# Kernel tuning notes

Measured on AMD Instinct MI355X. Metric: run time of the kernel, lower is better.

The kernel has to match this reference:

```python
"""Hybrid bidirectional encoder trunk: DEPTH=2 layers applied to two request groups with the same weights.

Inputs:
  x_prompt (BATCH, SEQ, D_MODEL), x_sample (DEC_BATCH, DEC_SEQ, D_MODEL)
  c_prompt (BATCH, D_MODEL), c_sample (DEC_BATCH, D_MODEL)  per-sequence conditioning vectors
  per-layer weights stacked on a leading DEPTH axis
Outputs:
  (y_prompt (BATCH, SEQ, D_MODEL), y_sample (DEC_BATCH, DEC_SEQ, D_MODEL))

Each layer: half-step SwiGLU FFN -> parallel head-group token mixing
(Fourier | bidirectional chunked GLA | bidirectional RG-LRU | Conformer conv module)
-> half-step SwiGLU FFN. Every sub-layer is wrapped in sandwich RMSNorm with
adaLN shift / scale / gate computed from c.
"""
import jax
import jax.numpy as jnp
from jax import lax

D_MODEL = 2048
BATCH = 1
SEQ = 8192
DEPTH = 2
DEC_BATCH = 4
DEC_SEQ = 8192

MIX_WIDTH = D_MODEL
GROUP_WIDTH = MIX_WIDTH // 4
FNET_GROUPS = 4
FNET_GROUP_DIM = GROUP_WIDTH // FNET_GROUPS
GLA_HEADS = 4
GLA_DK = GROUP_WIDTH // (2 * GLA_HEADS)
GLA_DV = GROUP_WIDTH // GLA_HEADS
GLA_RANK = 16
GLA_TAU = 16.0
GLA_CHUNK = 64
LRU_WIDTH = GROUP_WIDTH
LRU_BLOCKS = 8
LRU_BLOCK_DIM = LRU_WIDTH // LRU_BLOCKS
LRU_C = 8.0
LRU_TAPS = 4
CONF_WIDTH = GROUP_WIDTH
CONF_TAPS = 31
D_FF = 5632
N_SUB = 3
EPS = 1e-6
MIX_IN_SIZES = (GROUP_WIDTH, GLA_HEADS * GLA_DK, GLA_HEADS * GLA_DK, GLA_HEADS * GLA_DV, GLA_HEADS * GLA_DV, 2 * GLA_RANK, LRU_WIDTH, LRU_WIDTH, 2 * CONF_WIDTH)
MIX_IN_WIDTH = sum(MIX_IN_SIZES)


def rms_norm(x, g):
    xf = x.astype(jnp.float32)
    y = xf * lax.rsqrt(jnp.mean(xf * xf, axis=-1, keepdims=True) + EPS)
    return (y * g.astype(jnp.float32)).astype(x.dtype)


def layer_norm(x, g, b):
    xf = x.astype(jnp.float32)
    xc = xf - jnp.mean(xf, axis=-1, keepdims=True)
    y = xc * lax.rsqrt(jnp.mean(xc * xc, axis=-1, keepdims=True) + EPS)
    return (y * g.astype(jnp.float32) + b.astype(jnp.float32)).astype(x.dtype)


def depthwise_conv(x, w, pad_left, pad_right):
    return lax.conv_general_dilated(
        x, w[:, None, :].astype(x.dtype), window_strides=(1,),
        padding=[(pad_left, pad_right)],
        dimension_numbers=('NWC', 'WIO', 'NWC'),
        feature_group_count=x.shape[-1])


def swiglu(h, w_in, w_out):
    up, gate = jnp.split(h @ w_in, 2, axis=-1)
    return (jax.nn.silu(gate) * up) @ w_out


def flip(t):
    return jnp.flip(t, axis=1)


def fourier_mix(u):
    B, S, _ = u.shape
    uf = u.astype(jnp.float32).reshape(B, S, FNET_GROUPS, FNET_GROUP_DIM)
    y = jnp.fft.fft2(uf, axes=(1, 3), norm='ortho').real
    return y.reshape(B, S, GROUP_WIDTH).astype(u.dtype)


def gla_scan(q, k, v, log_a):
    B, S, H, DK = q.shape
    DV = v.shape[-1]
    n = S // GLA_CHUNK

    def to_chunks(t):
        return t.astype(jnp.float32).reshape(B, n, GLA_CHUNK, H, t.shape[-1]).transpose(1, 0, 3, 2, 4)

    qc, kc, vc, gc = to_chunks(q), to_chunks(k), to_chunks(v), to_chunks(log_a)
    mask = jnp.tril(jnp.ones((GLA_CHUNK, GLA_CHUNK), dtype=bool))[:, :, None]

    def step(state, inp):
        qi, ki, vi, gi = inp
        b = jnp.cumsum(gi, axis=2)
        o_inter = jnp.einsum('bhtk,bhkv->bhtv', qi * jnp.exp(b), state)
        diff = b[:, :, :, None, :] - b[:, :, None, :, :]
        decay = jnp.exp(jnp.where(mask, diff, -jnp.inf))
        scores = jnp.einsum('bhtk,bhsk,bhtsk->bhts', qi, ki, decay)
        o_intra = jnp.einsum('bhts,bhsv->bhtv', scores, vi)
        b_last = b[:, :, -1:, :]
        new_state = jnp.exp(b_last[:, :, 0, :])[..., None] * state + jnp.einsum(
            'bhsk,bhsv->bhkv', ki * jnp.exp(b_last - b), vi)
        return new_state, o_inter + o_intra

    state0 = jnp.zeros((B, H, DK, DV), jnp.float32)
    _, out = lax.scan(step, state0, (qc, kc, vc, gc))
    return out.transpose(1, 0, 3, 2, 4).reshape(B, S, H, DV)


def rglru_direction(x, conv_w, conv_b, w_a, b_a, w_x, b_x, lam):
    B, S, W = x.shape
    xc = depthwise_conv(x, conv_w, LRU_TAPS - 1, 0) + conv_b
    xb = xc.reshape(B, S, LRU_BLOCKS, LRU_BLOCK_DIM)
    r = jax.nn.sigmoid((jnp.einsum('bsni,nij->bsnj', xb, w_a).reshape(B, S, W) + b_a).astype(jnp.float32))
    i = jax.nn.sigmoid((jnp.einsum('bsni,nij->bsnj', xb, w_x).reshape(B, S, W) + b_x).astype(jnp.float32))
    log_a = -LRU_C * r * jax.nn.softplus(-lam.astype(jnp.float32))
    a = jnp.exp(log_a)
    u = jnp.sqrt(-jnp.expm1(2.0 * log_a)) * (i * xc.astype(jnp.float32))

    def combine(left, right):
        a_l, h_l = left
        a_r, h_r = right
        return a_l * a_r, a_r * h_l + h_r

    _, hs = lax.associative_scan(combine, (a, u), axis=1)
    return hs.astype(x.dtype)


def hybrid_mixer(h, w_mix_in, gla_w_alpha, gla_b_alpha, gla_norm_g,
                 lru_conv_w, lru_conv_b, lru_w_a, lru_b_a, lru_w_x, lru_b_x, lru_lambda,
                 conf_dw_w, conf_dw_b, conf_ln_g, conf_ln_b, w_mix_out):
    B, S, _ = h.shape
    offsets = [sum(MIX_IN_SIZES[:j + 1]) for j in range(len(MIX_IN_SIZES) - 1)]
    f_in, q, k, v, o_gate, a_lr, r_in, r_gate, c_in = jnp.split(h @ w_mix_in, offsets, axis=-1)

    y_f = fourier_mix(f_in)

    q = q.reshape(B, S, GLA_HEADS, GLA_DK) * (GLA_DK ** -0.5)
    k = k.reshape(B, S, GLA_HEADS, GLA_DK)
    v = v.reshape(B, S, GLA_HEADS, GLA_DV)
    z = jnp.einsum('bsdr,drk->bsdk', a_lr.reshape(B, S, 2, GLA_RANK), gla_w_alpha) + gla_b_alpha
    log_a = (jax.nn.log_sigmoid(z.astype(jnp.float32)) / GLA_TAU).reshape(B, S, 2, GLA_HEADS, GLA_DK)
    o_fwd = gla_scan(q, k, v, log_a[:, :, 0])
    o_bwd = flip(gla_scan(flip(q), flip(k), flip(v), flip(log_a[:, :, 1])))
    o = rms_norm((o_fwd + o_bwd).astype(h.dtype), gla_norm_g) * jax.nn.silu(o_gate.reshape(B, S, GLA_HEADS, GLA_DV))
    y_g = o.reshape(B, S, GROUP_WIDTH)

    h_fwd = rglru_direction(r_in, lru_conv_w[0], lru_conv_b[0], lru_w_a[0], lru_b_a[0],
                            lru_w_x[0], lru_b_x[0], lru_lambda[0])
    h_bwd = flip(rglru_direction(flip(r_in), lru_conv_w[1], lru_conv_b[1], lru_w_a[1], lru_b_a[1],
                                 lru_w_x[1], lru_b_x[1], lru_lambda[1]))
    y_r = (h_fwd + h_bwd) * jax.nn.gelu(r_gate)

    c_val, c_g = jnp.split(c_in, 2, axis=-1)
    u = c_val * jax.nn.sigmoid(c_g)
    u = depthwise_conv(u, conf_dw_w, CONF_TAPS // 2, CONF_TAPS // 2) + conf_dw_b
    y_c = jax.nn.silu(layer_norm(u, conf_ln_g, conf_ln_b))

    return jnp.concatenate([y_f, y_g, y_r, y_c], axis=-1) @ w_mix_out


def encoder_layer(x, c, w_ada, b_ada, g_pre, g_post, ffn1_w_in, ffn1_w_out, ffn2_w_in, ffn2_w_out,
                  w_mix_in, gla_w_alpha, gla_b_alpha, gla_norm_g,
                  lru_conv_w, lru_conv_b, lru_w_a, lru_b_a, lru_w_x, lru_b_x, lru_lambda,
                  conf_dw_w, conf_dw_b, conf_ln_g, conf_ln_b, w_mix_out):
    B = x.shape[0]
    mod = (jax.nn.silu(c) @ w_ada + b_ada).reshape(B, N_SUB, 3, D_MODEL)[:, :, :, None, :]

    def pre(t, j):
        return rms_norm(t, g_pre[j]) * (1.0 + mod[:, j, 1]) + mod[:, j, 0]

    def post(t, out, j, w):
        return t + w * mod[:, j, 2] * rms_norm(out, g_post[j])

    x = post(x, swiglu(pre(x, 0), ffn1_w_in, ffn1_w_out), 0, 0.5)
    x = post(x, hybrid_mixer(pre(x, 1), w_mix_in, gla_w_alpha, gla_b_alpha, gla_norm_g,
                             lru_conv_w, lru_conv_b, lru_w_a, lru_b_a, lru_w_x, lru_b_x, lru_lambda,
                             conf_dw_w, conf_dw_b, conf_ln_g, conf_ln_b, w_mix_out), 1, 1.0)
    x = post(x, swiglu(pre(x, 2), ffn2_w_in, ffn2_w_out), 2, 0.5)
    return x


def setup_inputs(seed: int = 0) -> dict:
    key = jax.random.key(seed)
    L, D = DEPTH, D_MODEL
    ks = jax.random.split(key, 28)

    def nrm(j, shape, scale):
        return scale * jax.random.normal(ks[j], shape, jnp.float32)

    a_c = jax.random.uniform(ks[22], (L, 2, LRU_WIDTH), jnp.float32, 0.9, 0.999)
    sig = a_c ** (1.0 / LRU_C)
    lru_lambda = jnp.log(sig) - jnp.log1p(-sig)
    return {
        'x_prompt': nrm(0, (BATCH, SEQ, D), 1.0),
        'x_sample': nrm(1, (DEC_BATCH, DEC_SEQ, D), 1.0),
        'c_prompt': nrm(2, (BATCH, D), 1.0),
        'c_sample': nrm(3, (DEC_BATCH, D), 1.0),
        'w_ada': nrm(4, (L, D, N_SUB * 3 * D), 0.5 * D ** -0.5),
        'b_ada': nrm(5, (L, N_SUB * 3 * D), 0.01),
        'g_pre': 1.0 + nrm(6, (L, N_SUB, D), 0.02),
        'g_post': 1.0 + nrm(7, (L, N_SUB, D), 0.02),
        'ffn1_w_in': nrm(8, (L, D, 2 * D_FF), D ** -0.5),
        'ffn1_w_out': nrm(9, (L, D_FF, D), D_FF ** -0.5),
        'ffn2_w_in': nrm(10, (L, D, 2 * D_FF), D ** -0.5),
        'ffn2_w_out': nrm(11, (L, D_FF, D), D_FF ** -0.5),
        'w_mix_in': nrm(12, (L, D, MIX_IN_WIDTH), D ** -0.5),
        'gla_w_alpha': nrm(13, (L, 2, GLA_RANK, GLA_HEADS * GLA_DK), GLA_RANK ** -0.5),
        'gla_b_alpha': nrm(14, (L, 2, GLA_HEADS * GLA_DK), 0.1),
        'gla_norm_g': 1.0 + nrm(15, (L, GLA_DV), 0.02),
        'lru_conv_w': nrm(16, (L, 2, LRU_TAPS, LRU_WIDTH), LRU_TAPS ** -0.5),
        'lru_conv_b': nrm(17, (L, 2, LRU_WIDTH), 0.01),
        'lru_w_a': nrm(18, (L, 2, LRU_BLOCKS, LRU_BLOCK_DIM, LRU_BLOCK_DIM), LRU_BLOCK_DIM ** -0.5),
        'lru_b_a': nrm(19, (L, 2, LRU_WIDTH), 0.01),
        'lru_w_x': nrm(20, (L, 2, LRU_BLOCKS, LRU_BLOCK_DIM, LRU_BLOCK_DIM), LRU_BLOCK_DIM ** -0.5),
        'lru_b_x': nrm(21, (L, 2, LRU_WIDTH), 0.01),
        'lru_lambda': lru_lambda,
        'conf_dw_w': nrm(23, (L, CONF_TAPS, CONF_WIDTH), CONF_TAPS ** -0.5),
        'conf_dw_b': nrm(24, (L, CONF_WIDTH), 0.01),
        'conf_ln_g': 1.0 + nrm(25, (L, CONF_WIDTH), 0.02),
        'conf_ln_b': nrm(26, (L, CONF_WIDTH), 0.01),
        'w_mix_out': nrm(27, (L, MIX_WIDTH, D), MIX_WIDTH ** -0.5),
    }


def reference(x_prompt, x_sample, c_prompt, c_sample, w_ada, b_ada, g_pre, g_post,
              ffn1_w_in, ffn1_w_out, ffn2_w_in, ffn2_w_out, w_mix_in,
              gla_w_alpha, gla_b_alpha, gla_norm_g,
              lru_conv_w, lru_conv_b, lru_w_a, lru_b_a, lru_w_x, lru_b_x, lru_lambda,
              conf_dw_w, conf_dw_b, conf_ln_g, conf_ln_b, w_mix_out):
    def run(x, c):
        for l in range(DEPTH):
            x = encoder_layer(x, c, w_ada[l], b_ada[l], g_pre[l], g_post[l],
                              ffn1_w_in[l], ffn1_w_out[l], ffn2_w_in[l], ffn2_w_out[l],
                              w_mix_in[l], gla_w_alpha[l], gla_b_alpha[l], gla_norm_g[l],
                              lru_conv_w[l], lru_conv_b[l], lru_w_a[l], lru_b_a[l],
                              lru_w_x[l], lru_b_x[l], lru_lambda[l],
                              conf_dw_w[l], conf_dw_b[l], conf_ln_g[l], conf_ln_b[l], w_mix_out[l])
        return x

    y_prompt = run(x_prompt, c_prompt)
    y_sample = run(x_sample, c_sample)
    return (y_prompt, y_sample)
```

## Files before the change

kernel.hip:

```cpp
#include <hip/hip_runtime.h>
#include <cstdio>
#include <cstdint>
#define MK_ONE_LAUNCH 1
namespace pg8 {
#define PG8_LAS __attribute__((address_space(3)))
typedef unsigned short bf16_t;
typedef short bf16x8 __attribute__((ext_vector_type(8)));
typedef float f32x4 __attribute__((ext_vector_type(4)));
typedef unsigned u32x4 __attribute__((ext_vector_type(4)));
constexpr int BM = 256, BK = 64, HALF = 128, HTB = HALF * BK * 2  , STAGE_BYTES = 8 * HTB, NXCD = 8;

__host__ __device__ __forceinline__ int lds_byte(int r, int c) { const int st = (r >> 4) * 2 + (c >> 5), rr = r & 15, cc = c & 31, ob = rr * 64 + cc * 2; return st * 1024 + (ob ^ (((ob >> 9) & 1) << 5)); }
__host__ __device__ __forceinline__ void stage_rc(int b, int& R, int& C) { const int st = b / 1024, sb = b % 1024, swz = sb ^ (((sb >> 9) & 1) << 5); R = (st >> 1) * 16 + swz / 64; C = (st & 1) * 32 + (swz % 64) / 2; }
__host__ __device__ __forceinline__ int perm32(int rho) { const int n = rho >> 4, i = rho & 15; return 8 * (i >> 2) + 4 * n + (i & 3); }

struct Unit { int pm, pn; };
struct Gemm { const bf16_t* A; const bf16_t* Bt; int M, N, K; };

struct StaticOrder {
    int nM, nN, nwg, G, c, WGM;
    __host__ __device__ void init(int M, int N, int G_, int c_, int wgm = 8) { nM = M / BM; nN = N / BM; nwg = nM * nN; G = G_; c = c_; WGM = wgm; }
    __host__ __device__ bool next(int i, Unit& u) const {
        const long L = (long)i * G + c; if (L >= nwg) return false;
        int wgid = (int)L; { const int q = nwg / NXCD, r = nwg % NXCD, xcd = wgid % NXCD, off = wgid / NXCD; wgid = (xcd < r ? xcd * (q + 1) : r * (q + 1) + (xcd - r) * q) + off; }
        const int nig = WGM * nN, gid = wgid / nig, fm = gid * WGM, gsz = (nM - fm) < WGM ? (nM - fm) : WGM;
        u.pm = fm + ((wgid % nig) % gsz); u.pn = (wgid % nig) / gsz; return true;
    }
    __device__ __forceinline__ void a_ready(const Unit&) const {}
    __device__ __forceinline__ void done(const Unit&) const {}
};

struct SameTileOrder : StaticOrder {
    __host__ __device__ bool next(int i, Unit& u) const { const bool ok = StaticOrder::next(i, u); u.pm = 0; u.pn = 0; return ok; }
};
typedef __bf16 bf16v2_t __attribute__((ext_vector_type(2))); typedef float f32x2_t __attribute__((ext_vector_type(2)));
__device__ __forceinline__ unsigned cvt_pk_bf16(float lo, float hi) { const f32x2_t v = {lo, hi}; const bf16v2_t b = __builtin_convertvector(v, bf16v2_t); return __builtin_bit_cast(unsigned, b); }

#define EPI_STORE(p, v) (*(p) = (v))
struct EpiBf16 {
    static constexpr bool PERM = true, AFTER_DRAIN = false;
    bf16_t* O; int ldc; int mode;
    __device__ __forceinline__ void operator()(const f32x4 (&acc)[2][2][4][2], const Unit& u, int wr, int wc, int fr, int fq) const {
        const int row0 = u.pm * BM + wr * 64 + fr; const int col0 = u.pn * BM + wc * 32 + 8 * fq;
        const int act = mode == 0 ? 0 : ((u.pn == 4 || u.pn == 5) ? 1 : ((u.pn == 8 || u.pn == 9) ? 2 : ((u.pn >= 10 && u.pn < 14) ? 3 : 0)));
        if (act == 3) {
            const int colg = 10 * BM + (u.pn - 10) * HALF + wc * 32 + 8 * fq;
#pragma unroll
            for (int ai = 0; ai < 2; ++ai)
#pragma unroll
                for (int m = 0; m < 4; ++m) { bf16_t* rowp = O + (size_t)(row0 + ai * HALF + m * 16) * ldc + colg; float h[8];
#pragma unroll
                    for (int n = 0; n < 2; ++n)
#pragma unroll
                        for (int j = 0; j < 4; ++j) { const float v = acc[ai][0][m][n][j], g = acc[ai][1][m][n][j]; h[n * 4 + j] = v * __builtin_amdgcn_rcpf(1.0f + __expf(-g)); }
                    u32x4 w; w.x = cvt_pk_bf16(h[0], h[1]); w.y = cvt_pk_bf16(h[2], h[3]); w.z = cvt_pk_bf16(h[4], h[5]); w.w = cvt_pk_bf16(h[6], h[7]);
                    EPI_STORE((u32x4*)rowp, w); }
            return; }
#pragma unroll
        for (int ai = 0; ai < 2; ++ai)
#pragma unroll
            for (int m = 0; m < 4; ++m) { bf16_t* rowp = O + (size_t)(row0 + ai * HALF + m * 16) * ldc + col0;
#pragma unroll
                for (int bj = 0; bj < 2; ++bj) { f32x4 v0 = acc[ai][bj][m][0], v1 = acc[ai][bj][m][1];
                    if (act == 1) {
#pragma unroll
                        for (int j = 0; j < 4; ++j) { v0[j] = v0[j] * __builtin_amdgcn_rcpf(1.0f + __expf(-v0[j])); v1[j] = v1[j] * __builtin_amdgcn_rcpf(1.0f + __expf(-v1[j])); } }
                    if (act == 2) {
#pragma unroll
                        for (int j = 0; j < 4; ++j) { v0[j] = v0[j] * __builtin_amdgcn_rcpf(1.0f + __expf(-1.5957691216f * (v0[j] + 0.044715f * v0[j] * v0[j] * v0[j])));
                            v1[j] = v1[j] * __builtin_amdgcn_rcpf(1.0f + __expf(-1.5957691216f * (v1[j] + 0.044715f * v1[j] * v1[j] * v1[j]))); } }
                    u32x4 w; w.x = cvt_pk_bf16(v0[0], v0[1]); w.y = cvt_pk_bf16(v0[2], v0[3]); w.z = cvt_pk_bf16(v1[0], v1[1]); w.w = cvt_pk_bf16(v1[2], v1[3]);
                    EPI_STORE((u32x4*)(rowp + bj * HALF), w); } }
    }
};
struct EpiSwiGLU {
    static constexpr bool PERM = true, AFTER_DRAIN = false;
    bf16_t* O; int ldc;
    __device__ __forceinline__ void operator()(const f32x4 (&acc)[2][2][4][2], const Unit& u, int wr, int wc, int fr, int fq) const {
        const int row0 = u.pm * BM + wr * 64 + fr; const int col0 = u.pn * HALF + wc * 32 + 8 * fq;
#pragma unroll
        for (int ai = 0; ai < 2; ++ai)
#pragma unroll
            for (int m = 0; m < 4; ++m) { bf16_t* rowp = O + (size_t)(row0 + ai * HALF + m * 16) * ldc + col0;
                float h[8];
#pragma unroll
                for (int n = 0; n < 2; ++n)
#pragma unroll
                    for (int j = 0; j < 4; ++j) { const float up = acc[ai][0][m][n][j], g = acc[ai][1][m][n][j];
                        h[n * 4 + j] = up * g * __builtin_amdgcn_rcpf(1.0f + __builtin_amdgcn_exp2f(g)); }
                u32x4 w; w.x = cvt_pk_bf16(h[0], h[1]); w.y = cvt_pk_bf16(h[2], h[3]); w.z = cvt_pk_bf16(h[4], h[5]); w.w = cvt_pk_bf16(h[6], h[7]);
                EPI_STORE((u32x4*)rowp, w); }
    }
};

template <class Epi, class Sched, bool ALIGN_EPI = false, bool SP2 = false>
__device__ __forceinline__ void gemm_phase(PG8_LAS unsigned char* lds, const Gemm g, const Sched& S, const Epi& E, const int tid) {
    const int wid = __builtin_amdgcn_readfirstlane(tid >> 6), lane = tid & 63, wr = wid >> 2, wc = wid & 3, fr = lane & 15, fq = lane >> 4;
    const int K = g.K, nt = K / BK;
    unsigned voffA[2], voffB[2];
#pragma unroll
    for (int i = 0; i < 2; ++i) { int R, C; stage_rc(tid * 16 + i * 8192, R, C); const int Rb = Epi::PERM ? ((R & ~31) + perm32(R & 31)) : R;
        voffA[i] = (unsigned)(R * K + C) * 2u; voffB[i] = (unsigned)(Rb * K + C) * 2u; }
    const size_t kstep = (size_t)(BK * 2);
    const size_t hstep = (size_t)HALF * K * 2;
    const size_t tstep = 2 * hstep;
    const unsigned ldsw = (unsigned)wid * 1024u;
    const int aoff = lds_byte(wr * 64 + fr, fq * 8), boff = lds_byte(wc * 32 + fr, fq * 8);
#define PG8_SA(b, h) (((b) * 2 + (h)) * HTB)
#define PG8_SB(b, h) ((4 + (b) * 2 + (h)) * HTB)
#define PG8_STAGE(bufoff, gbase, voff) do { _Pragma("unroll") for (int _i = 0; _i < 2; ++_i) \
        __builtin_amdgcn_global_load_lds((const unsigned*)((const char*)(gbase) + (voff)[_i]), (PG8_LAS unsigned*)(lds + (bufoff) + ldsw + _i * 8192), 16, 0, 0); } while (0)
#define PG8_LDA(dst, b, h) do { _Pragma("unroll") for (int m = 0; m < 4; ++m) _Pragma("unroll") for (int k = 0; k < 2; ++k) dst[m][k] = *(const PG8_LAS bf16x8*)(lds + PG8_SA(b, h) + aoff + m * 2048 + k * 1024); } while (0)
#define PG8_LDB(dst, b, h) do { _Pragma("unroll") for (int n = 0; n < 2; ++n) _Pragma("unroll") for (int k = 0; k < 2; ++k) dst[n][k] = *(const PG8_LAS bf16x8*)(lds + PG8_SB(b, h) + boff + n * 2048 + k * 1024); } while (0)
#define PG8_MMA(ai, bj, At, Bt) do { __builtin_amdgcn_s_setprio(1); _Pragma("unroll") for (int m = 0; m < 4; ++m) _Pragma("unroll") for (int n = 0; n < 2; ++n) _Pragma("unroll") for (int k = 0; k < 2; ++k) \
        acc[ai][bj][m][n] = __builtin_amdgcn_mfma_f32_16x16x32_bf16(Bt[n][k], At[m][k], acc[ai][bj][m][n], 0, 0, 0); __builtin_amdgcn_s_setprio(0); } while (0)
#define PG8_WAIT_V(n) asm volatile("s_waitcnt vmcnt(" #n ")" ::: "memory")
#define PG8_WAIT_L(n) asm volatile("s_waitcnt lgkmcnt(" #n ")" ::: "memory")
#define PG8_BAR __builtin_amdgcn_s_barrier()
#define PG8_SCHED __builtin_amdgcn_sched_barrier(0)
    Unit cur, nxt; int ui = 0;
    if (!S.next(0, cur)) return;
    f32x4 acc[2][2][4][2];
#pragma unroll
    for (int a = 0; a < 2; ++a)
#pragma unroll
        for (int b = 0; b < 2; ++b)
#pragma unroll
            for (int m = 0; m < 4; ++m)
#pragma unroll
                for (int n = 0; n < 2; ++n) acc[a][b][m][n] = (f32x4){0.f, 0.f, 0.f, 0.f};
    bf16x8 At[4][2], B0[2][2], B1[2][2];
    const char* cA = (const char*)g.A + (size_t)cur.pm * tstep; const char* cB = (const char*)g.Bt + (size_t)cur.pn * tstep;
    S.a_ready(cur);
    if constexpr (SP2) {
        PG8_STAGE(PG8_SB(0, 0), cB, voffB); PG8_STAGE(PG8_SB(0, 1), cB + hstep, voffB); PG8_STAGE(PG8_SA(0, 0), cA, voffA); PG8_STAGE(PG8_SA(0, 1), cA + hstep, voffA);
        if (wr == 1) PG8_BAR;
        PG8_WAIT_V(2); PG8_BAR;
        PG8_STAGE(PG8_SB(1, 0), cB + kstep, voffB); PG8_STAGE(PG8_SA(1, 0), cA + kstep, voffA); PG8_STAGE(PG8_SB(1, 1), cB + hstep + kstep, voffB);
        PG8_WAIT_V(6); PG8_BAR;
    } else {
        PG8_STAGE(PG8_SB(0, 0), cB, voffB); PG8_STAGE(PG8_SA(0, 0), cA, voffA); PG8_STAGE(PG8_SB(0, 1), cB + hstep, voffB); PG8_STAGE(PG8_SA(0, 1), cA + hstep, voffA);
        if (wr == 1) PG8_BAR;
        PG8_WAIT_V(4); PG8_BAR;
        PG8_STAGE(PG8_SB(1, 0), cB + kstep, voffB); PG8_STAGE(PG8_SA(1, 0), cA + kstep, voffA); PG8_STAGE(PG8_SB(1, 1), cB + hstep + kstep, voffB);
        PG8_WAIT_V(6); PG8_BAR;
    }
    for (;;) {
        const bool has_next = S.next(ui + 1, nxt);
        const char* nA = has_next ? (const char*)g.A + (size_t)nxt.pm * tstep : cA; const char* nB = has_next ? (const char*)g.Bt + (size_t)nxt.pn * tstep : cB;
        for (int t = 0; t < nt; t += 2) {
            const bool last = (t == nt - 2);
            const char* a1 = cA + (size_t)(t + 1) * kstep;
            const char* a2 = last ? nA : cA + (size_t)(t + 2) * kstep; const char* b2 = last ? nB : cB + (size_t)(t + 2) * kstep;
            const char* a3 = a2 + kstep; const char* b3 = b2 + kstep;
            if (last && has_next) S.a_ready(nxt);
            if constexpr (SP2) {
            PG8_LDB(B0, 0, 0); PG8_LDB(B1, 0, 1); PG8_SCHED; PG8_LDA(At, 0, 0); PG8_STAGE(PG8_SA(1, 1), a1 + hstep, voffA);
            PG8_WAIT_V(8); PG8_WAIT_L(0); PG8_BAR; PG8_MMA(0, 0, At, B0); PG8_MMA(0, 1, At, B1); PG8_BAR; PG8_SCHED;
            PG8_LDA(At, 0, 1); PG8_STAGE(PG8_SB(0, 0), b2, voffB); PG8_STAGE(PG8_SB(0, 1), b2 + hstep, voffB); PG8_STAGE(PG8_SA(0, 0), a2, voffA);
            PG8_WAIT_V(8); PG8_WAIT_L(0); PG8_BAR; PG8_MMA(1, 0, At, B0); PG8_MMA(1, 1, At, B1); PG8_BAR; PG8_SCHED;
            PG8_LDB(B0, 1, 0); PG8_LDB(B1, 1, 1); PG8_SCHED; PG8_LDA(At, 1, 0); PG8_STAGE(PG8_SA(0, 1), a2 + hstep, voffA);
            PG8_WAIT_V(8); PG8_WAIT_L(0); PG8_BAR; PG8_MMA(0, 0, At, B0); PG8_MMA(0, 1, At, B1); PG8_BAR; PG8_SCHED;
            PG8_LDA(At, 1, 1); PG8_STAGE(PG8_SB(1, 0), b3, voffB); PG8_STAGE(PG8_SB(1, 1), b3 + hstep, voffB); PG8_STAGE(PG8_SA(1, 0), a3, voffA);
            PG8_WAIT_V(8); PG8_WAIT_L(0); PG8_BAR; PG8_MMA(1, 0, At, B0); PG8_MMA(1, 1, At, B1); PG8_BAR; PG8_SCHED;
            } else {
            PG8_LDB(B0, 0, 0); PG8_SCHED; PG8_LDA(At, 0, 0); PG8_STAGE(PG8_SA(1, 1), a1 + hstep, voffA);
            PG8_WAIT_L(8); PG8_BAR; PG8_WAIT_L(0); PG8_MMA(0, 0, At, B0); PG8_BAR; PG8_SCHED;
            PG8_LDB(B1, 0, 1); PG8_STAGE(PG8_SB(0, 0), b2, voffB);
            PG8_BAR; PG8_WAIT_L(0); PG8_MMA(0, 1, At, B1); PG8_BAR;
            PG8_LDA(At, 0, 1); PG8_STAGE(PG8_SA(0, 0), a2, voffA);
            PG8_BAR; PG8_WAIT_L(0); PG8_MMA(1, 0, At, B0); PG8_BAR; PG8_SCHED;
            PG8_STAGE(PG8_SB(0, 1), b2 + hstep, voffB);
            PG8_WAIT_V(6); PG8_BAR; PG8_MMA(1, 1, At, B1); PG8_BAR;
            PG8_LDB(B0, 1, 0); PG8_SCHED; PG8_LDA(At, 1, 0); PG8_STAGE(PG8_SA(0, 1), a2 + hstep, voffA);
            PG8_WAIT_L(8); PG8_BAR; PG8_WAIT_L(0); PG8_MMA(0, 0, At, B0); PG8_BAR; PG8_SCHED;
            PG8_LDB(B1, 1, 1); PG8_STAGE(PG8_SB(1, 0), b3, voffB);
            PG8_BAR; PG8_WAIT_L(0); PG8_MMA(0, 1, At, B1); PG8_BAR;
            PG8_LDA(At, 1, 1); PG8_STAGE(PG8_SA(1, 0), a3, voffA);
            PG8_BAR; PG8_WAIT_L(0); PG8_MMA(1, 0, At, B0); PG8_BAR; PG8_SCHED;
            PG8_STAGE(PG8_SB(1, 1), b3 + hstep, voffB);
            PG8_WAIT_V(6); PG8_BAR; PG8_MMA(1, 1, At, B1); PG8_BAR;
            }
        }
        if constexpr (ALIGN_EPI) { if (wr == 0) PG8_BAR; }
        if constexpr (!Epi::AFTER_DRAIN) { E(acc, cur, wr, wc, fr, fq); S.done(cur); }
        if (!has_next) break;
#pragma unroll
        for (int a = 0; a < 2; ++a)
#pragma unroll
            for (int b = 0; b < 2; ++b)
#pragma unroll
                for (int m = 0; m < 4; ++m)
#pragma unroll
                    for (int n = 0; n < 2; ++n) acc[a][b][m][n] = (f32x4){0.f, 0.f, 0.f, 0.f};
        cur = nxt; cA = nA; cB = nB; ++ui;
        if constexpr (ALIGN_EPI) { if (wr == 1) PG8_BAR; }
    }
    PG8_WAIT_V(0);
    if constexpr (!ALIGN_EPI) { if (wr == 0) PG8_BAR; }
    PG8_BAR;
#undef PG8_SA
#undef PG8_SB
#undef PG8_STAGE
#undef PG8_LDA
#undef PG8_LDB
#undef PG8_MMA
#undef PG8_WAIT_V
#undef PG8_WAIT_L
#undef PG8_BAR
#undef PG8_SCHED
}
}
constexpr int D = 2048, SEQ = 8192, NSEQ = 5, M = NSEQ * SEQ, DFF = 5632, NUP = 2 * DFF, MIW = 4128, NLAYER = 2, NADA = 9 * D;
constexpr int NPC = 4352;
constexpr int NZ = 288;
constexpr int P_Q = 0, P_K = 256, P_V = 512, P_OG = 1024, P_RI = 1536, P_RG = 2048, P_CV = 2560, P_ZR = 3584, P_ZI = P_ZR + NZ, P_AL = P_ZI + NZ, P_PAD = P_AL + 32;
static_assert(P_PAD == 4192 && P_PAD <= NPC, "P columns");
constexpr float EPS = 1e-6f;
constexpr int NWAVES = 8, NTHR = 512;
constexpr int MOD_KS = 16;

constexpr size_t MiB = 1u << 20;
constexpr size_t WS_CTL = 0, CTL_ZERO_BYTES = 64 * 1024;
constexpr size_t WS_VEC = 1 * MiB;
constexpr size_t VEC_ELEMS = (size_t)NLAYER * 3 * NSEQ * D;
constexpr size_t WS_SMALL = 2 * MiB;
constexpr size_t SM_W1 = 0, SM_W2 = 64 * 1024, SM_WAT = 256 * 1024, SM_WXT = 512 * 1024, SM_SPT = 768 * 1024;
constexpr size_t WS_WUP = 3 * MiB;
constexpr size_t WS_WDN = 179 * MiB;
constexpr size_t WS_WMI = 267 * MiB;
constexpr size_t WS_WMO = 305 * MiB;
constexpr size_t WS_H = 321 * MiB;
constexpr size_t WS_U = 481 * MiB;
constexpr size_t WS_MODP = WS_U;
constexpr size_t WS_QD = 861 * MiB;
constexpr size_t WS_DD = 901 * MiB;
constexpr size_t WS_LSUM = 903 * MiB;
constexpr size_t WS_G = 921 * MiB;
constexpr size_t WS_FT = WS_G;
constexpr size_t WS_OI = WS_G + 80 * MiB;
constexpr size_t WS_LS = 1081 * MiB;
constexpr size_t WS_END = 1161 * MiB;
static_assert(WS_WUP + 4 * (size_t)NUP * D * 2 <= WS_WDN && WS_WDN + 4 * (size_t)D * DFF * 2 <= WS_WMI && WS_WMI + 2 * (size_t)NPC * D * 2 <= WS_WMO && WS_WMO + 2 * (size_t)D * D * 2 <= WS_H, "ws map 1");
static_assert(WS_H + (size_t)M * D * 2 <= WS_U && WS_U + (size_t)M * DFF * 2 <= WS_G && WS_U + (size_t)M * NPC * 2 <= WS_QD && WS_QD + 2 * (size_t)M * 256 * 2 <= WS_DD, "ws map 2");
static_assert(WS_DD + 5120 * 64 * 4 <= WS_LSUM && WS_LSUM + (size_t)NSEQ * 2 * 128 * 3 * 512 * 4 <= WS_G && WS_G + (size_t)M * D * 2 <= WS_LS && WS_LS + (size_t)5120 * 8192 * 2 <= WS_END, "ws map 3");
static_assert(WS_MODP + (size_t)NLAYER * MOD_KS * NSEQ * NADA * 4 <= WS_QD && WS_VEC + 3 * VEC_ELEMS * 4 <= WS_SMALL, "ws map 4");
constexpr int X16_SPLIT = 22528;
static_assert((size_t)X16_SPLIT * D * 2 <= 2 * (size_t)NUP * D * 2 && (size_t)(M - X16_SPLIT) * D * 2 <= 80 * MiB, "x16 parking");
constexpr int CW_BAR = 1024;

constexpr int RING_BYTES = 131072;
constexpr int MISC_OFF = 155648;
constexpr int LDS_BYTES = 159744;

#define DI __device__ __forceinline__
#define LAS __attribute__((address_space(3)))
typedef unsigned short bf16;
typedef unsigned v4u __attribute__((ext_vector_type(4)));
typedef unsigned v2u __attribute__((ext_vector_type(2)));
typedef float f32x4 __attribute__((ext_vector_type(4)));
typedef float f32x2 __attribute__((ext_vector_type(2)));
typedef short bf16x8 __attribute__((ext_vector_type(8)));
#define LDS_WAIT() asm volatile("s_waitcnt lgkmcnt(0)" ::: "memory")
#define LDS_BARRIER() do { asm volatile("s_waitcnt lgkmcnt(0)" ::: "memory"); __builtin_amdgcn_s_barrier(); asm volatile("" ::: "memory"); } while (0)
DI float bflo(unsigned w) { return __uint_as_float(w << 16); }
DI float bfhi(unsigned w) { return __uint_as_float(w & 0xffff0000u); }
DI float bf1(bf16 b) { return __uint_as_float((unsigned)b << 16); }
typedef __bf16 bf16v2 __attribute__((ext_vector_type(2)));
DI unsigned pk2(float lo, float hi) { const f32x2 v = {lo, hi}; const bf16v2 b = __builtin_convertvector(v, bf16v2); return __builtin_bit_cast(unsigned, b); }
DI bf16 f2bf(float f) { return (bf16)(pk2(f, 0.f) & 0xffffu); }
DI float sigm(float x) { return __builtin_amdgcn_rcpf(1.0f + __expf(-x)); }
DI float silu_f(float x) { return x * sigm(x); }
DI float gelu_tanh_f(float x) { return x * sigm(1.5957691216f * (x + 0.044715f * x * x * x)); }
DI float logsigmoid_f(float z) { return fminf(z, 0.f) - __logf(1.0f + __expf(-fabsf(z))); }
DI float wave_sum(float v) {
#pragma unroll
    for (int o = 1; o < 64; o <<= 1) v += __shfl_xor(v, o);
    return v;
}
DI f32x4 mfma16(bf16x8 a, bf16x8 b, f32x4 c) { return __builtin_amdgcn_mfma_f32_16x16x32_bf16(a, b, c, 0, 0, 0); }
DI bf16x8 mk8(v4u w) { return __builtin_bit_cast(bf16x8, w); }
DI bf16x8 mk8(v2u lo, v2u hi) { v4u w; w.x = lo.x; w.y = lo.y; w.z = hi.x; w.w = hi.y; return __builtin_bit_cast(bf16x8, w); }
DI void split8(const unsigned (&w)[8], bf16x8& ev, bf16x8& od) {
    v4u e, o;
    e.x = (w[0] & 0xffffu) | (w[1] << 16); e.y = (w[2] & 0xffffu) | (w[3] << 16); e.z = (w[4] & 0xffffu) | (w[5] << 16); e.w = (w[6] & 0xffffu) | (w[7] << 16);
    o.x = (w[0] >> 16) | (w[1] & 0xffff0000u); o.y = (w[2] >> 16) | (w[3] & 0xffff0000u); o.z = (w[4] >> 16) | (w[5] & 0xffff0000u); o.w = (w[6] >> 16) | (w[7] & 0xffff0000u);
    ev = __builtin_bit_cast(bf16x8, e); od = __builtin_bit_cast(bf16x8, o);
}

#define XB_TMO      128
#define XB_XCNT(j)  (256  + 64 * (j))
#define XB_XSUB(j)  (1280 + 64 * (j))
#define XB_XGEN(j)  (2304 + 64 * (j))
#define XB_TOP      3328
#define XB_TOPGEN   3392
#define XCD_BAR_WORDS 3456
#define XB_SPIN_CAP (1u << 22)
static_assert((CW_BAR + XCD_BAR_WORDS) * 4 <= (int)CTL_ZERO_BYTES, "barrier words inside the memset region");
__device__ __forceinline__ unsigned xb_ld(unsigned* p)              { return __hip_atomic_load(p, __ATOMIC_RELAXED, __HIP_MEMORY_SCOPE_AGENT); }
__device__ __forceinline__ unsigned xb_add(unsigned* p, unsigned v) { return __hip_atomic_fetch_add(p, v, __ATOMIC_RELAXED, __HIP_MEMORY_SCOPE_AGENT); }
__device__ __forceinline__ unsigned xb_xcc_id() { return (unsigned)__builtin_amdgcn_s_getreg((3 << 11) | 20) & 0xFu; }
#define XB_SPIN(cond, bar) do { unsigned _sp = 0; while (cond) { __builtin_amdgcn_s_sleep(1); \
    if ((++_sp & 255u) == 0u) { if (xb_ld(&(bar)[XB_TMO])) break; if (_sp > XB_SPIN_CAP) { atomicAdd(&(bar)[XB_TMO], 1u); break; } } } } while (0)
struct XcdBarrier { unsigned* bar; unsigned x; volatile LAS unsigned* st; };
__device__ __forceinline__ XcdBarrier xcd_barrier_post(unsigned* bar, volatile LAS unsigned* st) {
    XcdBarrier b; b.bar = bar; b.x = xb_xcc_id(); b.st = st;
    if (threadIdx.x == 0) (void)xb_add(&bar[XB_XCNT(b.x)], 1u);
    return b;
}
__device__ __forceinline__ void xcd_barrier_complete(unsigned* bar, unsigned x, unsigned& nloc, unsigned& nx) {
    const unsigned G = gridDim.x * gridDim.y * gridDim.z;
    unsigned sum, cnt, mine, sp = 0u;
    for (;;) {
        sum = 0u; cnt = 0u; mine = 0u;
#pragma unroll
        for (unsigned j = 0; j < 16; ++j) { const unsigned c = xb_ld(&bar[XB_XCNT(j)]); sum += c; cnt += (c > 0u) ? 1u : 0u; mine = (j == x) ? c : mine; }
        if (sum == G) break;
        __builtin_amdgcn_s_sleep(1);
        if ((++sp & 255u) == 0u) { if (xb_ld(&bar[XB_TMO])) break; if (sp > XB_SPIN_CAP) { atomicAdd(&bar[XB_TMO], 1u); break; } }
    }
    nloc = mine > 0u ? mine : 1u; nx = cnt > 0u ? cnt : 1u;
}
__device__ __forceinline__ void xcd_barrier(const XcdBarrier& b) {
    asm volatile("s_waitcnt vmcnt(0)" ::: "memory");
    __syncthreads();
    if (threadIdx.x == 0) {
        unsigned* bar = b.bar;
        __builtin_amdgcn_s_waitcnt(0);
        unsigned nloc = b.st[0], nx = b.st[1];
        if (nloc == 0u) { xcd_barrier_complete(bar, b.x, nloc, nx); b.st[0] = nloc; b.st[1] = nx; }
        const unsigned old = xb_add(&bar[XB_XSUB(b.x)], 1u);
        const unsigned gen = old / nloc;
        if (old + 1u == (gen + 1u) * nloc) {
            __builtin_amdgcn_fence(__ATOMIC_RELEASE, "agent");
            asm volatile("s_waitcnt vmcnt(0)" ::: "memory");
            const unsigned og = xb_add(&bar[XB_TOP], 1u);
            const unsigned tg = og / nx;
            if (og + 1u == (tg + 1u) * nx) xb_add(&bar[XB_TOPGEN], 1u);
            else XB_SPIN(xb_ld(&bar[XB_TOPGEN]) == tg, bar);
            __builtin_amdgcn_fence(__ATOMIC_ACQUIRE, "agent");
            xb_add(&bar[XB_XGEN(b.x)], 1u);
            asm volatile("s_waitcnt vmcnt(0)" ::: "memory");
        } else {
            XB_SPIN(xb_ld(&bar[XB_XGEN(b.x)]) == gen, bar);
            __builtin_amdgcn_fence(__ATOMIC_ACQUIRE, "agent");
            asm volatile("s_waitcnt vmcnt(0)" ::: "memory");
        }
    }
    __syncthreads();
}

struct Frame {
    LAS unsigned char* lds;
    int tid, lane, wave, bid, G, gw, NGW;
    float* out; unsigned char* ws;
};
DI void transpose_item(const float* W, int Nsrc, int K, bf16* WT, int n0, int k0, int dst_row0, LAS float* scr, int lane, float scale = 1.0f) {
#pragma unroll 8
    for (int i = 0; i < 32; ++i) { const int kk = 2 * i + (lane >> 5); scr[kk * 33 + (lane & 31)] = scale * W[(size_t)(k0 + kk) * Nsrc + n0 + (lane & 31)]; }
    LDS_WAIT(); asm volatile("" ::: "memory");
    const int c = lane & 7;
#pragma unroll
    for (int j = 0; j < 4; ++j) { const int n = (lane >> 3) + 8 * j; const LAS float* s = scr + (8 * c) * 33 + n;
        v4u o; o.x = pk2(s[0 * 33], s[1 * 33]); o.y = pk2(s[2 * 33], s[3 * 33]); o.z = pk2(s[4 * 33], s[5 * 33]); o.w = pk2(s[6 * 33], s[7 * 33]);
        *(v4u*)(WT + (size_t)(dst_row0 + n) * K + k0 + 8 * c) = o; }
    LDS_WAIT(); asm volatile("" ::: "memory");
}
DI int mixin_dst_row(int n) {
    if (n < 768) return P_Q + (n - 512);
    if (n < 1024) return P_K + (n - 768);
    if (n < 1536) return P_V + (n - 1024);
    if (n < 2048) return P_OG + (n - 1536);
    if (n < 2080) return P_AL + (n - 2048);
    if (n < 2592) return P_RI + (n - 2080);
    if (n < 3104) return P_RG + (n - 2592);
    if (n < 3616) { const int j = n - 3104; return P_CV + 256 * (j / 128) + (j % 128); }
    { const int j = n - 3616; return P_CV + 256 * (j / 128) + 128 + (j % 128); }
}
struct ProArgs { const float *c_prompt, *c_sample, *w_ada, *w1in, *w1out, *w2in, *w2out, *wmi, *wmo, *lru_wa, *lru_wx, *lru_lam; };
DI void prologue_a(const Frame& F, const ProArgs& A) {
    unsigned char* ws = F.ws;
    LAS float* scr = (LAS float*)(F.lds + F.wave * 8704);
    LAS float* sc = (LAS float*)(F.lds + 69632);
    LAS float* ctab = (LAS float*)(F.lds + 69632 + 40960);
    for (int i = F.tid; i < NSEQ * D; i += NTHR) { const float c = i < D ? A.c_prompt[i] : A.c_sample[i - D]; sc[i] = silu_f(c); }
    if (F.tid < 128) ctab[F.tid] = __builtin_amdgcn_cosf((float)F.tid * (1.0f / 128.0f)) * 0.08838834764831845f;
    __syncthreads();
    constexpr int I_UP = (D / 64) * (NUP / 32), I_DN = (DFF / 64) * (D / 32), I_MI = (D / 64) * ((MIW - 512) / 32), I_MO = (D / 64) * (D / 32), I_FOLD = 32 * (2 * NZ / 32), I_PAD = NPC - P_PAD, I_MOD = MOD_KS * (NADA / 256);
    constexpr int I_LAYER = 2 * I_UP + 2 * I_DN + I_MI + I_MO + I_FOLD + I_PAD + I_MOD;
    for (int it = F.gw; it < NLAYER * I_LAYER; it += F.NGW) {
        const int l = it / I_LAYER; int r = it - l * I_LAYER;
        if (r < I_MOD) {
            const int ks = r / (NADA / 256), cb = r % (NADA / 256), n = cb * 256 + F.lane * 4;
            const float* wp = A.w_ada + ((size_t)l * D + ks * 128) * NADA + n;
            f32x4 acc[NSEQ];
#pragma unroll
            for (int s = 0; s < NSEQ; ++s) acc[s] = (f32x4){0.f, 0.f, 0.f, 0.f};
#pragma unroll 8
            for (int k = 0; k < 128; ++k) { const f32x4 w = *(const f32x4*)(wp + (size_t)k * NADA);
#pragma unroll
                for (int s = 0; s < NSEQ; ++s) acc[s] += w * sc[s * D + ks * 128 + k]; }
            float* mp = (float*)(ws + WS_MODP) + ((size_t)(l * MOD_KS + ks) * NSEQ) * NADA + n;
#pragma unroll
            for (int s = 0; s < NSEQ; ++s) *(f32x4*)(mp + (size_t)s * NADA) = acc[s];
            continue; }
        r -= I_MOD;
        if (r < 2 * I_UP) {
            const int f = r / I_UP; r -= f * I_UP; const int kb = r / (NUP / 32), nb = r % (NUP / 32), n0 = nb * 32;
            const int j0 = n0 < DFF ? n0 : n0 - DFF, dst = 256 * (j0 / 128) + (n0 < DFF ? 0 : 128) + (j0 % 128);
            transpose_item((f ? A.w2in : A.w1in) + (size_t)l * D * NUP, NUP, D, (bf16*)(ws + WS_WUP) + (size_t)(l * 2 + f) * NUP * D, n0, kb * 64, dst, scr, F.lane, n0 < DFF ? -0.6931471805599453f : -1.4426950408889634f); continue; }
        r -= 2 * I_UP;
        if (r < 2 * I_DN) {
            const int f = r / I_DN; r -= f * I_DN; const int kb = r / (D / 32), nb = r % (D / 32);
            transpose_item((f ? A.w2out : A.w1out) + (size_t)l * DFF * D, D, DFF, (bf16*)(ws + WS_WDN) + (size_t)(l * 2 + f) * D * DFF, nb * 32, kb * 64, nb * 32, scr, F.lane); continue; }
        r -= 2 * I_DN;
        if (r < I_MI) {
            const int kb = r / ((MIW - 512) / 32), nb = r % ((MIW - 512) / 32), n0 = 512 + nb * 32;
            transpose_item(A.wmi + (size_t)l * D * MIW, MIW, D, (bf16*)(ws + WS_WMI) + (size_t)l * NPC * D, n0, kb * 64, mixin_dst_row(n0), scr, F.lane); continue; }
        r -= I_MI;
        if (r < I_MO) {
            const int kb = r / (D / 32), nb = r % (D / 32);
            transpose_item(A.wmo + (size_t)l * D * D, D, D, (bf16*)(ws + WS_WMO) + (size_t)l * D * D, nb * 32, kb * 64, nb * 32, scr, F.lane); continue; }
        r -= I_MO;
        if (r < I_FOLD) {
            constexpr int NRB = 2 * NZ / 32; const int kb = r / NRB, rb = r % NRB, reim = rb / (NZ / 32), q0 = (rb % (NZ / 32)) * 32;
            const float* wbase = A.wmi + (size_t)l * D * MIW + (size_t)(kb * 64 + F.lane) * MIW;
            float acc[32];
#pragma unroll
            for (int j = 0; j < 32; ++j) acc[j] = 0.f;
            if (q0 < 256) {
                const int g = q0 >> 6, cp0 = q0 & 63; const float* wrow = wbase + g * 128;
                for (int c4 = 0; c4 < 32; ++c4) { const f32x4 w = *(const f32x4*)(wrow + c4 * 4);
#pragma unroll
                    for (int e = 0; e < 4; ++e) { const int c = c4 * 4 + e;
#pragma unroll
                        for (int j = 0; j < 32; ++j) acc[j] += w[e] * ctab[(c * (cp0 + j) + reim * 32) & 127]; } }
            } else if (reim == 0) {
                for (int c4 = 0; c4 < 32; ++c4) {
#pragma unroll
                    for (int g = 0; g < 4; ++g) { const f32x4 w = *(const f32x4*)(wbase + g * 128 + c4 * 4); acc[g] += ((w[0] - w[1]) + (w[2] - w[3])) * 0.08838834764831845f; } }
            }
            bf16* dst = (bf16*)(ws + WS_WMI) + (size_t)l * NPC * D + (size_t)((reim ? P_ZI : P_ZR) + q0) * D + kb * 64 + F.lane;
#pragma unroll
            for (int j = 0; j < 32; ++j) dst[(size_t)j * D] = f2bf(acc[j]);
            continue; }
        r -= I_FOLD;
        {
            v4u* dst = (v4u*)((bf16*)(ws + WS_WMI) + (size_t)l * NPC * D + (size_t)(P_PAD + r) * D);
#pragma unroll
            for (int j = 0; j < 4; ++j) dst[F.lane + 64 * j] = (v4u){0u, 0u, 0u, 0u}; }
    }
    const int gt = F.bid * NTHR + F.tid, NGT = F.G * NTHR;
    bf16* W1 = (bf16*)(ws + WS_SMALL + SM_W1); bf16* W2 = (bf16*)(ws + WS_SMALL + SM_W2);
    for (int i = gt; i < 128 * 128; i += NGT) {
        const int m = i >> 7, k = i & 127, ro = m >> 6, k1 = m & 63, ri = k >> 6, s1 = k & 63; const float ph = (float)((k1 * s1) & 63) * (1.0f / 64.0f);
        const float cs = __builtin_amdgcn_cosf(ph), sn = __builtin_amdgcn_sinf(ph); const float v = (ro == ri) ? cs : (ro == 0 ? sn : -sn);
        W1[i] = f2bf(v * 0.125f); }
    for (int i = gt; i < 128 * 256; i += NGT) {
        const int k2 = i >> 8, k = i & 255, ri = k >> 7, s2 = k & 127; const float ph = (float)((k2 * s2) & 127) * (1.0f / 128.0f);
        W2[i] = f2bf((ri ? __builtin_amdgcn_sinf(ph) : __builtin_amdgcn_cosf(ph)) * 0.08838834764831845f); }
    bf16* WAT = (bf16*)(ws + WS_SMALL + SM_WAT); bf16* WXT = (bf16*)(ws + WS_SMALL + SM_WXT);
    for (int i = gt; i < NLAYER * 2 * 8 * 4096; i += NGT) {
        const int mat = i >> 12, j = (i >> 6) & 63, ii = i & 63; const size_t src = (size_t)mat * 4096 + ii * 64 + j;
        WAT[i] = f2bf(A.lru_wa[src]); WXT[i] = f2bf(A.lru_wx[src]); }
    float* SPT = (float*)(ws + WS_SMALL + SM_SPT);
    for (int i = gt; i < NLAYER * 2 * 512; i += NGT) SPT[i] = log1pf(__expf(-A.lru_lam[i]));
}
DI void prologue_b(const Frame& F, const float* b_ada, const float* g_pre, const float* g_post) {
    const float* modp = (const float*)(F.ws + WS_MODP);
    float* premul = (float*)(F.ws + WS_VEC); float* preadd = premul + VEC_ELEMS; float* postmul = preadd + VEC_ELEMS;
    const int gt = F.bid * NTHR + F.tid, NGT = F.G * NTHR;
    for (int i = gt; i < (int)VEC_ELEMS; i += NGT) {
        const int d = i % D, s = (i / D) % NSEQ, lj = i / (D * NSEQ), l = lj / 3, j = lj % 3;
        float v[3];
#pragma unroll
        for (int t = 0; t < 3; ++t) { const int col = (j * 3 + t) * D + d; float a = b_ada[(size_t)l * NADA + col];
            for (int ks = 0; ks < MOD_KS; ++ks) a += modp[((size_t)(l * MOD_KS + ks) * NSEQ + s) * NADA + col];
            v[t] = a; }
        premul[i] = g_pre[lj * D + d] * (1.0f + v[1]); preadd[i] = v[0]; postmul[i] = (j == 1 ? 1.0f : 0.5f) * v[2] * g_post[lj * D + d];
    }
}
struct X16 { bf16* lo; bf16* hi; int split; };
DI bf16* x16_row(const X16& X, int m) { return m < X.split ? X.lo + (size_t)m * D : X.hi + (size_t)(m - X.split) * D; }
template <bool HAS_G, int XIN>
struct NormIn { v4u g[4]; v4u xb[4]; f32x4 xf[XIN == 0 ? 8 : 1]; };
template <bool HAS_G, int XIN>
DI void norm_load(NormIn<HAS_G, XIN>& I, int m, int lane, const float* xp, const float* xs, const X16& xi, const bf16* Gs) {
    if (XIN == 0) { const float* xr = m < SEQ ? xp + (size_t)m * D : xs + (size_t)(m - SEQ) * D;
#pragma unroll
        for (int j = 0; j < 4; ++j) { I.xf[2 * j] = *(const f32x4*)(xr + 8 * lane + 512 * j); I.xf[2 * j + 1] = *(const f32x4*)(xr + 8 * lane + 512 * j + 4); } }
    else { const bf16* xr = x16_row(xi, m);
#pragma unroll
        for (int j = 0; j < 4; ++j) I.xb[j] = *(const v4u*)(xr + 8 * lane + 512 * j); }
    if (HAS_G) {
#pragma unroll
        for (int j = 0; j < 4; ++j) I.g[j] = *(const v4u*)(Gs + (size_t)m * D + 8 * lane + 512 * j); }
}
template <bool HAS_G, int XIN, int XOUT, bool WRITE_H>
DI void norm_rows(const Frame& F, const float* xp, const float* xs, const X16 xi, const X16 xo, float* out, const bf16* Gs, bf16* H, const float* postmul, const float* premul, const float* preadd, const float pscale = 1.0f) {
    LAS float* VPM = (LAS float*)F.lds; LAS float* VNM = VPM + D; LAS float* VNA = VNM + D;
    const bool lds_vec = (SEQ % F.NGW) == 0; int s_staged = -1;
    NormIn<HAS_G, XIN> nx;
    if (F.gw < M) norm_load<HAS_G, XIN>(nx, F.gw, F.lane, xp, xs, xi, Gs);
#pragma unroll 1
    for (int m = F.gw; m < M; m += F.NGW) {
        const int s = m / SEQ;
        const NormIn<HAS_G, XIN> cu = nx;
        if (m + F.NGW < M) norm_load<HAS_G, XIN>(nx, m + F.NGW, F.lane, xp, xs, xi, Gs);
        if (lds_vec && s != s_staged) {
            LDS_BARRIER();
            for (int i = F.tid; i < D / 4; i += NTHR) { if (HAS_G) *(LAS f32x4*)(VPM + 4 * i) = *(const f32x4*)(postmul + (size_t)s * D + 4 * i);
                if (WRITE_H) { *(LAS f32x4*)(VNM + 4 * i) = *(const f32x4*)(premul + (size_t)s * D + 4 * i); *(LAS f32x4*)(VNA + 4 * i) = *(const f32x4*)(preadd + (size_t)s * D + 4 * i); } }
            LDS_BARRIER(); s_staged = s; }
        f32x4 x[4][2];
#pragma unroll
        for (int j = 0; j < 4; ++j) {
            if (XIN == 0) { x[j][0] = cu.xf[XIN == 0 ? 2 * j : 0]; x[j][1] = cu.xf[XIN == 0 ? 2 * j + 1 : 0]; }
            else { const v4u w = cu.xb[j]; x[j][0] = (f32x4){bflo(w.x), bfhi(w.x), bflo(w.y), bfhi(w.y)}; x[j][1] = (f32x4){bflo(w.z), bfhi(w.z), bflo(w.w), bfhi(w.w)}; } }
        if (HAS_G) {
            f32x4 o[4][2]; float ss = 0.f;
#pragma unroll
            for (int j = 0; j < 4; ++j) { const v4u w = cu.g[j];
                o[j][0] = (f32x4){bflo(w.x), bfhi(w.x), bflo(w.y), bfhi(w.y)}; o[j][1] = (f32x4){bflo(w.z), bfhi(w.z), bflo(w.w), bfhi(w.w)};
#pragma unroll
                for (int h = 0; h < 2; ++h) ss += (o[j][h][0] * o[j][h][0] + o[j][h][1] * o[j][h][1]) + (o[j][h][2] * o[j][h][2] + o[j][h][3] * o[j][h][3]); }
            const float rinv = pscale * __builtin_amdgcn_rsqf(wave_sum(ss) * (1.0f / D) + EPS);
            const float* pm = postmul + (size_t)s * D;
#pragma unroll
            for (int j = 0; j < 4; ++j)
#pragma unroll
                for (int h = 0; h < 2; ++h) { const f32x4 p = lds_vec ? *(const LAS f32x4*)(VPM + 8 * F.lane + 512 * j + 4 * h) : *(const f32x4*)(pm + 8 * F.lane + 512 * j + 4 * h); x[j][h] += p * (o[j][h] * rinv); }
        }
        if (XOUT == 1) { bf16* xw = x16_row(xo, m);
#pragma unroll
            for (int j = 0; j < 4; ++j) { v4u w; w.x = pk2(x[j][0][0], x[j][0][1]); w.y = pk2(x[j][0][2], x[j][0][3]); w.z = pk2(x[j][1][0], x[j][1][1]); w.w = pk2(x[j][1][2], x[j][1][3]);
                *(v4u*)(xw + 8 * F.lane + 512 * j) = w; } }
        if (XOUT == 2) {
#pragma unroll
            for (int j = 0; j < 4; ++j) { *(f32x4*)(out + (size_t)m * D + 8 * F.lane + 512 * j) = x[j][0]; *(f32x4*)(out + (size_t)m * D + 8 * F.lane + 512 * j + 4) = x[j][1]; } }
        if (WRITE_H) {
            float ss = 0.f;
#pragma unroll
            for (int j = 0; j < 4; ++j)
#pragma unroll
                for (int h = 0; h < 2; ++h) ss += (x[j][h][0] * x[j][h][0] + x[j][h][1] * x[j][h][1]) + (x[j][h][2] * x[j][h][2] + x[j][h][3] * x[j][h][3]);
            const float rinv = __builtin_amdgcn_rsqf(wave_sum(ss) * (1.0f / D) + EPS);
            const float* pm = premul + (size_t)s * D; const float* pa = preadd + (size_t)s * D;
#pragma unroll
            for (int j = 0; j < 4; ++j) { f32x4 h0, h1;
                { const f32x4 a = lds_vec ? *(const LAS f32x4*)(VNM + 8 * F.lane + 512 * j) : *(const f32x4*)(pm + 8 * F.lane + 512 * j), b = lds_vec ? *(const LAS f32x4*)(VNA + 8 * F.lane + 512 * j) : *(const f32x4*)(pa + 8 * F.lane + 512 * j); h0 = x[j][0] * rinv * a + b; }
                { const f32x4 a = lds_vec ? *(const LAS f32x4*)(VNM + 8 * F.lane + 512 * j + 4) : *(const f32x4*)(pm + 8 * F.lane + 512 * j + 4), b = lds_vec ? *(const LAS f32x4*)(VNA + 8 * F.lane + 512 * j + 4) : *(const f32x4*)(pa + 8 * F.lane + 512 * j + 4); h1 = x[j][1] * rinv * a + b; }
                v4u w; w.x = pk2(h0[0], h0[1]); w.y = pk2(h0[2], h0[3]); w.z = pk2(h1[0], h1[1]); w.w = pk2(h1[2], h1[3]);
                *(v4u*)(H + (size_t)m * D + 8 * F.lane + 512 * j) = w; }
        }
    }
}
DI void stage_matrix(const Frame& F, const bf16* src, int rows, int cols, int pitch_bytes) {
    const int per_row = cols / 8;
    for (int i = F.tid; i < rows * per_row; i += NTHR) { const int r = i / per_row, c = i % per_row;
        *(LAS v4u*)(F.lds + r * pitch_bytes + c * 16) = *(const v4u*)(src + (size_t)r * cols + c * 8); }
}
DI void fourier_a(const Frame& F) {
    const bf16* P = (const bf16*)(F.ws + WS_U); bf16* FT = (bf16*)(F.ws + WS_FT);
    __syncthreads();
    stage_matrix(F, (const bf16*)(F.ws + WS_SMALL + SM_W1), 128, 128, 272);
    __syncthreads();
    const int l15 = F.lane & 15, quad = F.lane >> 4;
    constexpr int NSL = NZ / 32;
    for (int task = F.gw; task < NSEQ * 128 * NSL; task += F.NGW) {
        const int cs = task % NSL, s2 = (task / NSL) & 127, seq = task / (NSL * 128);
        f32x4 acc[8][2];
#pragma unroll
        for (int a = 0; a < 8; ++a) { acc[a][0] = (f32x4){0.f, 0.f, 0.f, 0.f}; acc[a][1] = (f32x4){0.f, 0.f, 0.f, 0.f}; }
        const bf16* zb = P + (size_t)(seq * SEQ + s2) * NPC + P_ZR + cs * 32 + 2 * l15;
#pragma unroll 2
        for (int kk = 0; kk < 4; ++kk) {
            const int reim = kk >> 1, s1b = (kk & 1) * 32 + quad * 8;
            bf16x8 be, bo; unsigned w[8];
#pragma unroll
            for (int j = 0; j < 8; ++j) w[j] = *(const unsigned*)(zb + (size_t)(s1b + j) * 128 * NPC + reim * NZ);
            split8(w, be, bo);
#pragma unroll
            for (int mt = 0; mt < 8; ++mt) { const bf16x8 a = *(const LAS bf16x8*)(F.lds + (mt * 16 + l15) * 272 + (kk * 32 + quad * 8) * 2);
                acc[mt][0] = mfma16(a, be, acc[mt][0]); acc[mt][1] = mfma16(a, bo, acc[mt][1]); }
        }
#pragma unroll
        for (int mt = 0; mt < 4; ++mt)
#pragma unroll
            for (int r = 0; r < 4; ++r) { const int k1 = mt * 16 + quad * 4 + r; const float ph = (float)((s2 * k1) & 8191) * (1.0f / 8192.0f);
                const float c = __builtin_amdgcn_cosf(ph), s = __builtin_amdgcn_sinf(ph);
                bf16* o = FT + ((((size_t)seq * 64 + k1) * 128 + s2) * 2) * NZ + cs * 32 + 2 * l15;
                const float tr0 = acc[mt][0][r], ti0 = acc[mt + 4][0][r], tr1 = acc[mt][1][r], ti1 = acc[mt + 4][1][r];
                *(unsigned*)o = pk2(tr0 * c + ti0 * s, tr1 * c + ti1 * s);
                *(unsigned*)(o + NZ) = pk2(ti0 * c - tr0 * s, ti1 * c - tr1 * s); }
    }
}
DI void fourier_b(const Frame& F) {
    const bf16* FT = (const bf16*)(F.ws + WS_FT); bf16* Y = (bf16*)(F.ws + WS_H);
    __syncthreads();
    stage_matrix(F, (const bf16*)(F.ws + WS_SMALL + SM_W2), 128, 256, 528);
    __syncthreads();
    const int l15 = F.lane & 15, quad = F.lane >> 4;
    constexpr int NSL = NZ / 32;
    for (int task = F.gw; task < NSEQ * 64 * NSL; task += F.NGW) {
        const int cs = task % NSL, k1 = (task / NSL) & 63, seq = task / (NSL * 64);
        f32x4 acc[8][2];
#pragma unroll
        for (int a = 0; a < 8; ++a) { acc[a][0] = (f32x4){0.f, 0.f, 0.f, 0.f}; acc[a][1] = (f32x4){0.f, 0.f, 0.f, 0.f}; }
        const bf16* tb = FT + (((size_t)seq * 64 + k1) * 128) * 2 * NZ + cs * 32 + 2 * l15;
#pragma unroll 2
        for (int kk = 0; kk < 8; ++kk) {
            const int reim = kk >> 2, s2b = (kk & 3) * 32 + quad * 8;
            bf16x8 be, bo; unsigned w[8];
#pragma unroll
            for (int j = 0; j < 8; ++j) w[j] = *(const unsigned*)(tb + ((size_t)(s2b + j) * 2 + reim) * NZ);
            split8(w, be, bo);
#pragma unroll
            for (int mt = 0; mt < 8; ++mt) { const bf16x8 a = *(const LAS bf16x8*)(F.lds + (mt * 16 + l15) * 528 + (kk * 32 + quad * 8) * 2);
                acc[mt][0] = mfma16(a, be, acc[mt][0]); acc[mt][1] = mfma16(a, bo, acc[mt][1]); }
        }
        const int q = cs * 32 + 2 * l15, g = q >> 6, j = q & 63;
        bf16* yrow = Y + (size_t)seq * SEQ * D;
#pragma unroll
        for (int mt = 0; mt < 8; ++mt)
#pragma unroll
            for (int r = 0; r < 4; ++r) { const int k = k1 + 64 * (mt * 16 + quad * 4 + r), km = (SEQ - k) & (SEQ - 1); const float v0 = acc[mt][0][r], v1 = acc[mt][1][r];
                if (cs < 8) { *(unsigned*)(yrow + (size_t)k * D + g * 128 + j) = pk2(v0, v1);
                    bf16* ym = yrow + (size_t)km * D + g * 128 + 127 - j; ym[0] = f2bf(v1); if (j > 0) ym[1] = f2bf(v0); }
                else if (l15 < 2) { yrow[(size_t)k * D + (2 * l15) * 128 + 64] = f2bf(v0); yrow[(size_t)k * D + (2 * l15 + 1) * 128 + 64] = f2bf(v1); } }
    }
}

typedef short s16x4 __attribute__((ext_vector_type(4)));
DI v2u lds_tr16(LAS unsigned char* p) { const s16x4 v = __builtin_amdgcn_ds_read_tr16_b64_v4i16((LAS s16x4*)p); return __builtin_bit_cast(v2u, v); }
constexpr int G1W_REG = 16384;
DI int g1w_img(int c, int t, int u) { return c * 128 + (((t ^ ((c >> 1) & 3)) << 2) + u) * 8; }
DI int g1w_vimg(int row, int blk) { return row * 256 + ((blk ^ (row & 7)) << 5); }
template <int VAR = 0>
DI void gla_g1(const Frame& F, const float* w_alpha  , const float* b_alpha  ) {
    const bf16* P = (const bf16*)(F.ws + WS_U); bf16* OI = (bf16*)(F.ws + WS_OI); bf16* LS = (bf16*)(F.ws + WS_LS); bf16* QD = (bf16*)(F.ws + WS_QD); float* DD = (float*)(F.ws + WS_DD);
    constexpr int NITEM = NSEQ * 4 * 128 * 2;
    LDS_BARRIER();
#pragma unroll 1
    for (int item = F.NGW - 1 - F.gw; item < NITEM; item += F.NGW) {
    int lane_ = F.lane; asm volatile("" : "+v"(lane_));
    const int l15 = lane_ & 15, quad = lane_ >> 4, q4 = l15 >> 2, p4 = l15 & 3;
    LAS unsigned char* W = F.lds + F.wave * G1W_REG;
    bf16x8 sel[2];
#pragma unroll
    for (int e = 0; e < 2; ++e) { const bool on = quad == 2 * e + (l15 >> 3); const int jj = l15 & 7; const unsigned word = (jj & 1) ? 0x3F800000u : 0x00003F80u;
        v4u w; w.x = (on && (jj >> 1) == 0) ? word : 0u; w.y = (on && (jj >> 1) == 1) ? word : 0u; w.z = (on && (jj >> 1) == 2) ? word : 0u; w.w = (on && (jj >> 1) == 3) ? word : 0u; sel[e] = mk8(w); }
        const int dir = item & 1, cn = (item >> 1) & 127, h = (item >> 8) & 3, seq = item >> 10;
        const size_t m0 = (size_t)seq * SEQ + cn * 64;
        v4u al[4];
#pragma unroll
        for (int t = 0; t < 4; ++t) { const int tau = 16 * t + l15; const bf16* row = P + (m0 + (dir ? 63 - tau : tau)) * NPC;
            const v4u a = *(const v4u*)(row + P_AL + dir * 16 + 8 * (quad & 1)); al[t] = quad < 2 ? a : (v4u){0u, 0u, 0u, 0u}; }
        f32x4 z[4][4];
        {   bf16x8 wh[4], wl[4]; float ba[4];
#pragma unroll
            for (int ct = 0; ct < 4; ++ct) { const int c = 16 * ct + l15; float w[8];
#pragma unroll
                for (int j = 0; j < 8; ++j) { const float v = w_alpha[(dir * 16 + 8 * (quad & 1) + j) * 256 + h * 64 + c]; w[j] = quad < 2 ? v : 0.f; }
                v4u hw, lw;
                hw.x = pk2(w[0], w[1]); hw.y = pk2(w[2], w[3]); hw.z = pk2(w[4], w[5]); hw.w = pk2(w[6], w[7]);
                lw.x = pk2(w[0] - bflo(hw.x), w[1] - bfhi(hw.x)); lw.y = pk2(w[2] - bflo(hw.y), w[3] - bfhi(hw.y)); lw.z = pk2(w[4] - bflo(hw.z), w[5] - bfhi(hw.z)); lw.w = pk2(w[6] - bflo(hw.w), w[7] - bfhi(hw.w));
                wh[ct] = mk8(hw); wl[ct] = mk8(lw); ba[ct] = b_alpha[dir * 256 + h * 64 + c]; }
#pragma unroll
            for (int t = 0; t < 4; ++t)
#pragma unroll
                for (int ct = 0; ct < 4; ++ct) { f32x4 a = (f32x4){ba[ct], ba[ct], ba[ct], ba[ct]}; a = mfma16(mk8(al[t]), wh[ct], a); z[t][ct] = mfma16(mk8(al[t]), wl[ct], a); } }
        __builtin_amdgcn_sched_barrier(0);
        v4u qa[4][2], ka[4][2];
#pragma unroll
        for (int t = 0; t < 4; ++t) { const int tau = 16 * t + l15; const bf16* row = P + (m0 + (dir ? 63 - tau : tau)) * NPC;
#pragma unroll
            for (int kk = 0; kk < 2; ++kk) { qa[t][kk] = *(const v4u*)(row + P_Q + h * 64 + 32 * kk + 8 * quad); ka[t][kk] = *(const v4u*)(row + P_K + h * 64 + 32 * kk + 8 * quad); } }
        __builtin_amdgcn_sched_barrier(0);
        float run[4] = {0.f, 0.f, 0.f, 0.f};
#pragma unroll
        for (int t = 0; t < 4; ++t)
#pragma unroll
            for (int ct = 0; ct < 4; ++ct) { const f32x4 zz = z[t][ct];
                const float p0 = logsigmoid_f(zz[0]) * (1.0f / 16.0f), p1 = p0 + logsigmoid_f(zz[1]) * (1.0f / 16.0f), p2 = p1 + logsigmoid_f(zz[2]) * (1.0f / 16.0f), p3 = p2 + logsigmoid_f(zz[3]) * (1.0f / 16.0f);
                const float s0 = __shfl(p3, l15), s1 = __shfl(p3, l15 + 16), s2 = __shfl(p3, l15 + 32), s3 = __shfl(p3, l15 + 48);
                const float base = run[ct] + ((quad > 0 ? s0 : 0.f) + (quad > 1 ? s1 : 0.f) + (quad > 2 ? s2 : 0.f));
                z[t][ct] = (f32x4){base + p0, base + p1, base + p2, base + p3}; run[ct] += (s0 + s1) + (s2 + s3); }
        float dtot[4];
#pragma unroll
        for (int ct = 0; ct < 4; ++ct) dtot[ct] = __expf(run[ct]);
        if (quad == 0) {
#pragma unroll
            for (int ct = 0; ct < 4; ++ct) DD[(size_t)item * 64 + 16 * ct + l15] = dtot[ct]; }
        v2u ktr[4][4];
#pragma unroll
        for (int t = 0; t < 4; ++t)
#pragma unroll
            for (int ct = 0; ct < 4; ++ct) { const f32x4 zero = (f32x4){0.f, 0.f, 0.f, 0.f};
                const f32x4 qc = mfma16(mk8(qa[t][ct >> 1]), sel[ct & 1], zero), kc = mfma16(mk8(ka[t][ct >> 1]), sel[ct & 1], zero);
                float qt[4], kt[4];
#pragma unroll
                for (int r = 0; r < 4; ++r) { const float e1 = __expf(z[t][ct][r] - run[ct]), e2 = __builtin_amdgcn_rcpf(e1); qt[r] = qc[r] * 0.125f * e1; kt[r] = kc[r] * e2;
                    const int tau = 16 * t + 4 * quad + r, trow = dir ? 63 - tau : tau;
                    QD[((size_t)dir * M + m0 + trow) * 256 + h * 64 + 16 * ct + l15] = f2bf(qt[r] * dtot[ct]); }
                const v2u qp = (v2u){pk2(qt[0], qt[1]), pk2(qt[2], qt[3])}, kp = (v2u){pk2(kt[0], kt[1]), pk2(kt[2], kt[3])};
                ktr[t][ct] = kp; const int off = g1w_img(16 * ct + l15, t, quad);
                *(LAS v2u*)(W + off) = kp; *(LAS v2u*)(W + 8192 + off) = qp; }
        __builtin_amdgcn_sched_barrier(0);
        v4u vv[16];
#pragma unroll
        for (int i = 0; i < 16; ++i) { const int tau = 4 * i + quad; vv[i] = *(const v4u*)(P + (m0 + (dir ? 63 - tau : tau)) * NPC + P_V + h * 128 + 8 * l15); }
        asm volatile("" ::: "memory");
        bf16x8 pf[4][2];
        {   bf16x8 kf[4][2];
#pragma unroll
            for (int si = 0; si < 4; ++si)
#pragma unroll
                for (int kk = 0; kk < 2; ++kk) kf[si][kk] = mk8(lds_tr16(W + g1w_img(32 * kk + 4 * quad + q4, si, p4)), lds_tr16(W + g1w_img(32 * kk + 16 + 4 * quad + q4, si, p4)));
#pragma unroll
            for (int ti = 0; ti < 4; ++ti) { bf16x8 qf[2]; f32x4 sc[4];
#pragma unroll
                for (int kk = 0; kk < 2; ++kk) qf[kk] = mk8(lds_tr16(W + 8192 + g1w_img(32 * kk + 4 * quad + q4, ti, p4)), lds_tr16(W + 8192 + g1w_img(32 * kk + 16 + 4 * quad + q4, ti, p4)));
#pragma unroll
                for (int si = 0; si < 4; ++si) { sc[si] = (f32x4){0.f, 0.f, 0.f, 0.f};
                    if (si <= ti) { sc[si] = mfma16(kf[si][0], qf[0], sc[si]); sc[si] = mfma16(kf[si][1], qf[1], sc[si]);
                        if (si == ti) {
#pragma unroll
                            for (int r = 0; r < 4; ++r) if (quad * 4 + r > l15) sc[si][r] = 0.f; } } }
#pragma unroll
                for (int k2 = 0; k2 < 2; ++k2) { v4u w; w.x = pk2(sc[2 * k2][0], sc[2 * k2][1]); w.y = pk2(sc[2 * k2][2], sc[2 * k2][3]); w.z = pk2(sc[2 * k2 + 1][0], sc[2 * k2 + 1][1]); w.w = pk2(sc[2 * k2 + 1][2], sc[2 * k2 + 1][3]); pf[ti][k2] = mk8(w); } } }
        asm volatile("" ::: "memory");
        __builtin_amdgcn_sched_barrier(0);
#pragma unroll
        for (int i = 0; i < 16; ++i) { const int tau = 4 * i + quad; *(LAS v4u*)(W + g1w_vimg(tau, l15 >> 1) + 16 * (l15 & 1)) = vv[i]; }
        asm volatile("" ::: "memory");
#pragma unroll
        for (int dt = 0; dt < 8; ++dt) { bf16x8 vt[2];
#pragma unroll
            for (int k2 = 0; k2 < 2; ++k2) { const int r0 = 32 * k2 + 4 * quad + q4; vt[k2] = mk8(lds_tr16(W + g1w_vimg(r0, dt) + 8 * p4), lds_tr16(W + g1w_vimg(r0 + 16, dt) + 8 * p4)); }
#pragma unroll
            for (int ti = 0; ti < 4; ++ti) { f32x4 acc = (f32x4){0.f, 0.f, 0.f, 0.f}; acc = mfma16(vt[0], pf[ti][0], acc); if (ti >= 2) acc = mfma16(vt[1], pf[ti][1], acc);
                *(v2u*)(OI + (((size_t)item * 4 + ti) * 8 + dt) * 256 + lane_ * 4) = (v2u){pk2(acc[0], acc[1]), pk2(acc[2], acc[3])}; }
#pragma unroll
            for (int ct = 0; ct < 4; ++ct) { f32x4 acc = (f32x4){0.f, 0.f, 0.f, 0.f};
#pragma unroll
                for (int k2 = 0; k2 < 2; ++k2) acc = mfma16(mk8(ktr[2 * k2][ct], ktr[2 * k2 + 1][ct]), vt[k2], acc);
                *(v2u*)(LS + (size_t)item * 8192 + ((dt * 4 + ct) * 64 + lane_) * 4) = (v2u){pk2(acc[0], acc[1]), pk2(acc[2], acc[3])}; } }
        asm volatile("" ::: "memory");
    }
}
DI void gla_g2(const Frame& F) {
    bf16* LS = (bf16*)(F.ws + WS_LS); const float* DD = (const float*)(F.ws + WS_DD);
    for (int it = F.NGW - 1 - F.gw; it < NSEQ * 4 * 2 * 32; it += F.NGW) {
        const int blk = it & 31, chain = it >> 5, dir = chain & 1, sh = chain >> 1;
        const int e = blk * 256 + F.lane * 4, cc = (blk & 3) * 16 + (F.lane >> 4) * 4;
        f32x4 S = (f32x4){0.f, 0.f, 0.f, 0.f};
#pragma unroll 1
        for (int sb = 0; sb < 128; sb += 8) {
            v2u w[8]; f32x4 dv[8];
#pragma unroll
            for (int u = 0; u < 8; ++u) { const int st = sb + u, cn = dir ? 127 - st : st; const size_t item = ((size_t)sh * 128 + cn) * 2 + dir;
                w[u] = *(const v2u*)(LS + item * 8192 + e); dv[u] = *(const f32x4*)(DD + item * 64 + cc); }
#pragma unroll
            for (int u = 0; u < 8; ++u) { const int st = sb + u, cn = dir ? 127 - st : st; const size_t item = ((size_t)sh * 128 + cn) * 2 + dir;
                *(v2u*)(LS + item * 8192 + e) = (v2u){pk2(S[0], S[1]), pk2(S[2], S[3])};
                S = dv[u] * S + (f32x4){bflo(w[u].x), bfhi(w[u].x), bflo(w[u].y), bfhi(w[u].y)}; }
        }
    }
}
DI void gla_g3(const Frame& F, const float* norm_g  ) {
    const bf16* P = (const bf16*)(F.ws + WS_U); const bf16* OI = (const bf16*)(F.ws + WS_OI); const bf16* LS = (const bf16*)(F.ws + WS_LS); const bf16* QD = (const bf16*)(F.ws + WS_QD); bf16* Y = (bf16*)(F.ws + WS_H);
    const int l15 = F.lane & 15, quad = F.lane >> 4;
    for (int task = F.gw; task < NSEQ * 4 * 128 * 4; task += F.NGW) {
        const int ti = task & 3, cn = (task >> 2) & 127, h = (task >> 9) & 3, seq = task >> 11;
        const size_t m = (size_t)seq * SEQ + cn * 64 + ti * 16 + l15;
        const size_t item0 = ((size_t)(seq * 4 + h) * 128 + cn) * 2;
        v2u oa[8], ob[8], og[8], qf[2][2][2], sf[8][2][2];
#pragma unroll
        for (int dt = 0; dt < 8; ++dt) { oa[dt] = *(const v2u*)(OI + ((item0 * 4 + ti) * 8 + dt) * 256 + F.lane * 4); ob[dt] = *(const v2u*)(OI + (((item0 + 1) * 4 + (3 - ti)) * 8 + dt) * 256 + (quad * 16 + 15 - l15) * 4);
            og[dt] = *(const v2u*)(P + m * NPC + P_OG + h * 128 + dt * 16 + quad * 4); }
#pragma unroll
        for (int dir = 0; dir < 2; ++dir) { const bf16* qd = QD + ((size_t)dir * M + m) * 256 + h * 64 + quad * 4;
#pragma unroll
            for (int kk = 0; kk < 2; ++kk) { qf[dir][kk][0] = *(const v2u*)(qd + kk * 32); qf[dir][kk][1] = *(const v2u*)(qd + kk * 32 + 16); } }
        f32x4 acc[8];
#pragma unroll
        for (int dir = 0; dir < 2; ++dir) { const bf16* ls = LS + (item0 + dir) * 8192 + F.lane * 4;
#pragma unroll
            for (int dt = 0; dt < 8; ++dt)
#pragma unroll
                for (int kk = 0; kk < 2; ++kk) { sf[dt][kk][0] = *(const v2u*)(ls + (dt * 4 + 2 * kk) * 256); sf[dt][kk][1] = *(const v2u*)(ls + (dt * 4 + 2 * kk + 1) * 256); }
            __builtin_amdgcn_sched_barrier(0);
            if (dir == 0) {
#pragma unroll
                for (int dt = 0; dt < 8; ++dt) acc[dt] = (f32x4){bflo(oa[dt].x) + bflo(ob[dt].x), bfhi(oa[dt].x) + bfhi(ob[dt].x), bflo(oa[dt].y) + bflo(ob[dt].y), bfhi(oa[dt].y) + bfhi(ob[dt].y)}; }
#pragma unroll
            for (int kk = 0; kk < 2; ++kk) { const bf16x8 bq = mk8(qf[dir][kk][0], qf[dir][kk][1]);
#pragma unroll
                for (int dt = 0; dt < 8; ++dt) acc[dt] = mfma16(mk8(sf[dt][kk][0], sf[dt][kk][1]), bq, acc[dt]); }
            __builtin_amdgcn_sched_barrier(0); }
        float ss = 0.f;
#pragma unroll
        for (int dt = 0; dt < 8; ++dt) ss += (acc[dt][0] * acc[dt][0] + acc[dt][1] * acc[dt][1]) + (acc[dt][2] * acc[dt][2] + acc[dt][3] * acc[dt][3]);
        ss += __shfl_xor(ss, 16); ss += __shfl_xor(ss, 32);
        const float rinv = __builtin_amdgcn_rsqf(ss * (1.0f / 128.0f) + EPS);
#pragma unroll
        for (int dt = 0; dt < 8; ++dt) { const v2u g = og[dt]; const f32x4 ng = *(const f32x4*)(norm_g + dt * 16 + quad * 4);
            const float y0 = acc[dt][0] * rinv * ng[0] * bflo(g.x), y1 = acc[dt][1] * rinv * ng[1] * bfhi(g.x), y2 = acc[dt][2] * rinv * ng[2] * bflo(g.y), y3 = acc[dt][3] * rinv * ng[3] * bfhi(g.y);
            *(v2u*)(Y + m * D + 512 + h * 128 + dt * 16 + quad * 4) = (v2u){pk2(y0, y1), pk2(y2, y3)}; }
    }
}

constexpr int LR_CW = 0, LR_CB = 16384, LR_WW = 20480, LR_WSTRIDE = 10496, LR_T = 8192;
constexpr int LRU_NCH = SEQ / 64;
constexpr size_t LRU_AU_OFF = (size_t)M * D / 2;
constexpr size_t LCAR_OFF = (size_t)NSEQ * 2 * LRU_NCH * 2 * 512;
struct LruArgs { const float *conv_w, *conv_b, *b_a, *b_x; };
template <bool PASS2>
DI void lru_pass(const Frame& F, const LruArgs& A, int layer) {
    const bf16* P = (const bf16*)(F.ws + WS_U); bf16* Y = (bf16*)(F.ws + WS_H); float* LSUM = (float*)(F.ws + WS_LSUM); unsigned* AU = (unsigned*)(F.out + LRU_AU_OFF);
    const bf16* WAT = (const bf16*)(F.ws + WS_SMALL + SM_WAT); const bf16* WXT = (const bf16*)(F.ws + WS_SMALL + SM_WXT); const float* SPT = (const float*)(F.ws + WS_SMALL + SM_SPT) + layer * 1024;
    LAS float* CW = (LAS float*)(F.lds + LR_CW); LAS float* CB = (LAS float*)(F.lds + LR_CB);
    __syncthreads();
    for (int i = F.tid; i < 2 * 4 * 512; i += NTHR) CW[i] = A.conv_w[i];
    for (int i = F.tid; i < 2 * 512; i += NTHR) CB[i] = A.conv_b[i];
    __syncthreads();
    const int l15 = F.lane & 15, quad = F.lane >> 4;
    for (int task = F.gw; task < NSEQ * LRU_NCH * 8; task += F.NGW) {
        const int blk = task & 7, cq = (task >> 3) & (LRU_NCH - 1), seq = task >> 10;
        const int t0 = cq * 64; const size_t mrow0 = (size_t)seq * SEQ;
#pragma unroll 1
        for (int dir = 0; dir < 2; ++dir) {
            const size_t wb = ((size_t)(layer * 2 + dir) * 8 + blk) * 4096;
            LAS unsigned char* ww = F.lds + LR_WW + F.wave * LR_WSTRIDE;
#pragma unroll
            for (int i = 0; i < 8; ++i) { const int ci = i * 64 + F.lane, row = ci >> 3, ch = ci & 7;
                *(LAS v4u*)(ww + row * 128 + ((ch ^ (row & 7)) << 4)) = *(const v4u*)(WXT + wb + ci * 8); }
            bf16x8 wa[4][2];
#pragma unroll
            for (int jt = 0; jt < 4; ++jt)
#pragma unroll
                for (int kk = 0; kk < 2; ++kk) wa[jt][kk] = *(const bf16x8*)(WAT + wb + (jt * 16 + l15) * 64 + kk * 32 + quad * 8);
            float ba[4], bx[4], sp[4];
#pragma unroll
            for (int jt = 0; jt < 4; ++jt) { const int ch = dir * 512 + blk * 64 + jt * 16 + l15; ba[jt] = A.b_a[ch]; bx[jt] = A.b_x[ch]; sp[jt] = -8.0f * SPT[ch]; }
            float carry[4], atot[4];
#pragma unroll
            for (int jt = 0; jt < 4; ++jt) { carry[jt] = 0.f; atot[jt] = 1.f; }
            if (PASS2) {
                const float* cp = LSUM + LCAR_OFF + ((size_t)((seq * 2 + dir) * LRU_NCH + cq)) * 512 + blk * 64 + l15;
#pragma unroll
                for (int jt = 0; jt < 4; ++jt) carry[jt] = cp[jt * 16];
            }
            v4u xr[2][4], xn[2][4];
            { const int tt0 = dir ? 3 : 0, tq = t0 + tt0 * 16 + l15;
#pragma unroll
              for (int kk = 0; kk < 2; ++kk)
#pragma unroll
                  for (int k = 0; k < 4; ++k) { const int tr = dir ? tq + 3 - k : tq - 3 + k; xr[kk][k] = (v4u){0u, 0u, 0u, 0u};
                      if (tr >= 0 && tr < SEQ) xr[kk][k] = *(const v4u*)(P + (mrow0 + tr) * NPC + P_RI + blk * 64 + kk * 32 + quad * 8); } }
#pragma unroll 1
            for (int ts = 0; ts < 4; ++ts) {
                const int tt = dir ? 3 - ts : ts, tb = t0 + tt * 16, t = tb + l15;
                if (ts < 3) { const int tqn = t0 + (dir ? 2 - ts : ts + 1) * 16 + l15;
#pragma unroll
                    for (int kk = 0; kk < 2; ++kk)
#pragma unroll
                        for (int k = 0; k < 4; ++k) { const int tr = dir ? tqn + 3 - k : tqn - 3 + k; xn[kk][k] = (v4u){0u, 0u, 0u, 0u};
                            if (tr >= 0 && tr < SEQ) xn[kk][k] = *(const v4u*)(P + (mrow0 + tr) * NPC + P_RI + blk * 64 + kk * 32 + quad * 8); } }
                bf16x8 af[2];
#pragma unroll
                for (int kk = 0; kk < 2; ++kk) { const int chb = blk * 64 + kk * 32 + quad * 8;
                    f32x4 x0 = *(const LAS f32x4*)(CB + dir * 512 + chb), x1 = *(const LAS f32x4*)(CB + dir * 512 + chb + 4);
#pragma unroll
                    for (int k = 0; k < 4; ++k) { const v4u w = xr[kk][k];
                        const f32x4 w0 = *(const LAS f32x4*)(CW + (dir * 4 + k) * 512 + chb), w1 = *(const LAS f32x4*)(CW + (dir * 4 + k) * 512 + chb + 4);
                        x0 += w0 * (f32x4){bflo(w.x), bfhi(w.x), bflo(w.y), bfhi(w.y)}; x1 += w1 * (f32x4){bflo(w.z), bfhi(w.z), bflo(w.w), bfhi(w.w)}; }
                    af[kk] = mk8((v4u){pk2(x0[0], x0[1]), pk2(x0[2], x0[3]), pk2(x1[0], x1[1]), pk2(x1[2], x1[3])}); }
#pragma unroll
                for (int jt = 0; jt < 4; ++jt) {
                    f32x4 ga = (f32x4){0.f, 0.f, 0.f, 0.f}, gx = (f32x4){0.f, 0.f, 0.f, 0.f};
#pragma unroll
                    for (int kk = 0; kk < 2; ++kk) { const int row = jt * 16 + l15, off = row * 128 + (((kk * 4 + quad) ^ (row & 7)) << 4);
                        ga = mfma16(af[kk], wa[jt][kk], ga); gx = mfma16(af[kk], *(const LAS bf16x8*)(ww + off), gx); }
                    const int ee = (jt & 1) * 16 + l15 - quad * 8; v4u idw;
                    idw.x = (ee == 0 ? 0x3f80u : 0u) | (ee == 1 ? 0x3f800000u : 0u); idw.y = (ee == 2 ? 0x3f80u : 0u) | (ee == 3 ? 0x3f800000u : 0u);
                    idw.z = (ee == 4 ? 0x3f80u : 0u) | (ee == 5 ? 0x3f800000u : 0u); idw.w = (ee == 6 ? 0x3f80u : 0u) | (ee == 7 ? 0x3f800000u : 0u);
                    const f32x4 xi = mfma16(af[jt >> 1], mk8(idw), (f32x4){0.f, 0.f, 0.f, 0.f});
                    float av[4], uv[4], lav[4];
#pragma unroll
                    for (int r = 0; r < 4; ++r) { const float rg = sigm(ga[r] + ba[jt]), ig = sigm(gx[r] + bx[jt]); const float la = rg * sp[jt];
                        lav[r] = la; av[r] = __expf(la); uv[r] = __builtin_amdgcn_sqrtf(fmaxf(1.0f - av[r] * av[r], 0.f)) * (ig * xi[r]); }
                    if (!PASS2) *(v4u*)(AU + ((((size_t)(task * 2 + dir) * 4 + tt) * 4 + jt) * 64 + F.lane) * 4) = (v4u){pk2(lav[0], lav[1]), pk2(lav[2], lav[3]), pk2(uv[0], uv[1]), pk2(uv[2], uv[3])};
                    float pp[4], hh[4]; float pa = 1.f, hl = 0.f;
#pragma unroll
                    for (int i = 0; i < 4; ++i) { const int r = dir ? 3 - i : i; hl = av[r] * hl + uv[r]; pa *= av[r]; pp[r] = pa; hh[r] = hl; }
                    float cin = carry[jt], tout = carry[jt], ptile = 1.f;
#pragma unroll
                    for (int i = 0; i < 4; ++i) { const int q = dir ? 3 - i : i; const float qa = __shfl(pa, l15 + 16 * q), qh = __shfl(hl, l15 + 16 * q);
                        const bool before = dir ? (q > quad) : (q < quad); if (before) cin = qa * cin + qh; tout = qa * tout + qh; ptile *= qa; }
                    carry[jt] = tout; atot[jt] *= ptile;
                    if (jt == 1) __builtin_amdgcn_sched_barrier(0);
                    if (PASS2) {
                        float hf[4];
#pragma unroll
                        for (int r = 0; r < 4; ++r) hf[r] = hh[r] + pp[r] * cin;
#pragma unroll
                        for (int r = 0; r < 4; ++r) *(LAS bf16*)(ww + LR_T + (quad * 4 + r) * 144 + (jt * 16 + l15) * 2) = f2bf(hf[r]);
                    }
                }
                if (PASS2) {
                    const int tok = F.lane >> 2, part = F.lane & 3; bf16* yp = Y + (mrow0 + tb + tok) * D + 1024 + blk * 64 + part * 16;
                    const v4u t0v = *(const LAS v4u*)(ww + LR_T + tok * 144 + part * 32), t1v = *(const LAS v4u*)(ww + LR_T + tok * 144 + part * 32 + 16);
                    if (dir == 0) { *(v4u*)yp = t0v; *(v4u*)(yp + 8) = t1v; }
                    else { const bf16* gp = P + (mrow0 + tb + tok) * NPC + P_RG + blk * 64 + part * 16;
                        const v4u f0 = *(const v4u*)yp, f1 = *(const v4u*)(yp + 8), g0 = *(const v4u*)gp, g1 = *(const v4u*)(gp + 8);
                        v4u o0, o1;
                        o0.x = pk2((bflo(f0.x) + bflo(t0v.x)) * bflo(g0.x), (bfhi(f0.x) + bfhi(t0v.x)) * bfhi(g0.x)); o0.y = pk2((bflo(f0.y) + bflo(t0v.y)) * bflo(g0.y), (bfhi(f0.y) + bfhi(t0v.y)) * bfhi(g0.y));
                        o0.z = pk2((bflo(f0.z) + bflo(t0v.z)) * bflo(g0.z), (bfhi(f0.z) + bfhi(t0v.z)) * bfhi(g0.z)); o0.w = pk2((bflo(f0.w) + bflo(t0v.w)) * bflo(g0.w), (bfhi(f0.w) + bfhi(t0v.w)) * bfhi(g0.w));
                        o1.x = pk2((bflo(f1.x) + bflo(t1v.x)) * bflo(g1.x), (bfhi(f1.x) + bfhi(t1v.x)) * bfhi(g1.x)); o1.y = pk2((bflo(f1.y) + bflo(t1v.y)) * bflo(g1.y), (bfhi(f1.y) + bfhi(t1v.y)) * bfhi(g1.y));
                        o1.z = pk2((bflo(f1.z) + bflo(t1v.z)) * bflo(g1.z), (bfhi(f1.z) + bfhi(t1v.z)) * bfhi(g1.z)); o1.w = pk2((bflo(f1.w) + bflo(t1v.w)) * bflo(g1.w), (bfhi(f1.w) + bfhi(t1v.w)) * bfhi(g1.w));
                        *(v4u*)yp = o0; *(v4u*)(yp + 8) = o1; }
                }
#pragma unroll
                for (int kk = 0; kk < 2; ++kk)
#pragma unroll
                    for (int k = 0; k < 4; ++k) xr[kk][k] = xn[kk][k];
            }
            if (!PASS2 && quad == 0) { float* s = LSUM + ((size_t)((seq * 2 + dir) * LRU_NCH + cq) * 2) * 512 + blk * 64 + l15;
#pragma unroll
                for (int jt = 0; jt < 4; ++jt) { s[jt * 16] = atot[jt]; s[512 + jt * 16] = carry[jt]; } }
        }
    }
}

DI void lru_out(const Frame& F) {
    const bf16* P = (const bf16*)(F.ws + WS_U); bf16* Y = (bf16*)(F.ws + WS_H); const float* LSUM = (const float*)(F.ws + WS_LSUM); const unsigned* AU = (const unsigned*)(F.out + LRU_AU_OFF);
    const int l15 = F.lane & 15, quad = F.lane >> 4;
    LAS unsigned char* tt_lds = F.lds + F.wave * 4096;
    for (int task = F.gw; task < NSEQ * LRU_NCH * 8; task += F.NGW) {
        const int blk = task & 7, cq = (task >> 3) & (LRU_NCH - 1), seq = task >> 10;
        const int t0 = cq * 64; const size_t mrow0 = (size_t)seq * SEQ;
#pragma unroll 1
        for (int dir = 0; dir < 2; ++dir) {
            float carry[4];
            { const float* cp = LSUM + LCAR_OFF + ((size_t)((seq * 2 + dir) * LRU_NCH + cq)) * 512 + blk * 64 + l15;
#pragma unroll
              for (int jt = 0; jt < 4; ++jt) carry[jt] = cp[jt * 16]; }
            v4u cur[4], nxt[4];
            { const int tt0 = dir ? 3 : 0;
#pragma unroll
              for (int jt = 0; jt < 4; ++jt) cur[jt] = *(const v4u*)(AU + ((((size_t)(task * 2 + dir) * 4 + tt0) * 4 + jt) * 64 + F.lane) * 4); }
#pragma unroll 1
            for (int ts = 0; ts < 4; ++ts) {
                const int tt = dir ? 3 - ts : ts, tb = t0 + tt * 16;
                const int tok = F.lane >> 2, part = F.lane & 3; bf16* yp = Y + (mrow0 + tb + tok) * D + 1024 + blk * 64 + part * 16;
                v4u f0 = (v4u){0u, 0u, 0u, 0u}, f1 = f0, g0 = f0, g1 = f0;
                if (dir == 1) { const bf16* gp = P + (mrow0 + tb + tok) * NPC + P_RG + blk * 64 + part * 16; f0 = *(const v4u*)yp; f1 = *(const v4u*)(yp + 8); g0 = *(const v4u*)gp; g1 = *(const v4u*)(gp + 8); }
                if (ts < 3) { const int ttn = dir ? 2 - ts : ts + 1;
#pragma unroll
                    for (int jt = 0; jt < 4; ++jt) nxt[jt] = *(const v4u*)(AU + ((((size_t)(task * 2 + dir) * 4 + ttn) * 4 + jt) * 64 + F.lane) * 4); }
#pragma unroll
                for (int jt = 0; jt < 4; ++jt) {
                    const v4u w = cur[jt];
                    float av[4], uv[4];
                    av[0] = __expf(bflo(w.x)); av[1] = __expf(bfhi(w.x)); av[2] = __expf(bflo(w.y)); av[3] = __expf(bfhi(w.y));
                    uv[0] = bflo(w.z); uv[1] = bfhi(w.z); uv[2] = bflo(w.w); uv[3] = bfhi(w.w);
                    float pp[4], hh[4]; float pa = 1.f, hl = 0.f;
#pragma unroll
                    for (int i = 0; i < 4; ++i) { const int r = dir ? 3 - i : i; hl = av[r] * hl + uv[r]; pa *= av[r]; pp[r] = pa; hh[r] = hl; }
                    float cin = carry[jt], tout = carry[jt];
#pragma unroll
                    for (int i = 0; i < 4; ++i) { const int q = dir ? 3 - i : i; const float qa = __shfl(pa, l15 + 16 * q), qh = __shfl(hl, l15 + 16 * q);
                        const bool before = dir ? (q > quad) : (q < quad); if (before) cin = qa * cin + qh; tout = qa * tout + qh; }
                    carry[jt] = tout;
#pragma unroll
                    for (int r = 0; r < 4; ++r) *(LAS bf16*)(tt_lds + (quad * 4 + r) * 144 + (jt * 16 + l15) * 2) = f2bf(hh[r] + pp[r] * cin);
                }
                const v4u t0v = *(const LAS v4u*)(tt_lds + tok * 144 + part * 32), t1v = *(const LAS v4u*)(tt_lds + tok * 144 + part * 32 + 16);
                if (dir == 0) { *(v4u*)yp = t0v; *(v4u*)(yp + 8) = t1v; }
                else { v4u o0, o1;
                    o0.x = pk2((bflo(f0.x) + bflo(t0v.x)) * bflo(g0.x), (bfhi(f0.x) + bfhi(t0v.x)) * bfhi(g0.x)); o0.y = pk2((bflo(f0.y) + bflo(t0v.y)) * bflo(g0.y), (bfhi(f0.y) + bfhi(t0v.y)) * bfhi(g0.y));
                    o0.z = pk2((bflo(f0.z) + bflo(t0v.z)) * bflo(g0.z), (bfhi(f0.z) + bfhi(t0v.z)) * bfhi(g0.z)); o0.w = pk2((bflo(f0.w) + bflo(t0v.w)) * bflo(g0.w), (bfhi(f0.w) + bfhi(t0v.w)) * bfhi(g0.w));
                    o1.x = pk2((bflo(f1.x) + bflo(t1v.x)) * bflo(g1.x), (bfhi(f1.x) + bfhi(t1v.x)) * bfhi(g1.x)); o1.y = pk2((bflo(f1.y) + bflo(t1v.y)) * bflo(g1.y), (bfhi(f1.y) + bfhi(t1v.y)) * bfhi(g1.y));
                    o1.z = pk2((bflo(f1.z) + bflo(t1v.z)) * bflo(g1.z), (bfhi(f1.z) + bfhi(t1v.z)) * bfhi(g1.z)); o1.w = pk2((bflo(f1.w) + bflo(t1v.w)) * bflo(g1.w), (bfhi(f1.w) + bfhi(t1v.w)) * bfhi(g1.w));
                    *(v4u*)yp = o0; *(v4u*)(yp + 8) = o1; }
#pragma unroll
                for (int jt = 0; jt < 4; ++jt) cur[jt] = nxt[jt];
            }
        }
    }
}

DI void lru_carry_scan(const Frame& F) {
    float* LSUM = (float*)(F.ws + WS_LSUM); float* LCAR = LSUM + LCAR_OFF;
    for (int it = F.gw - F.NGW / 2; it < NSEQ * 2 * 8; it += F.NGW) { if (it < 0) continue;
        const int blk = it & 7, sd = it >> 3, dir = sd & 1; const int ch = blk * 64 + F.lane;
        float car = 0.f;
#pragma unroll 1
        for (int pb = 0; pb < LRU_NCH; pb += 16) { float a[16], h[16];
#pragma unroll
            for (int u = 0; u < 16; ++u) { const int p = pb + u, cq = dir ? LRU_NCH - 1 - p : p; const float* s = LSUM + ((size_t)(sd * LRU_NCH + cq) * 2) * 512 + ch; a[u] = s[0]; h[u] = s[512]; }
#pragma unroll
            for (int u = 0; u < 16; ++u) { const int p = pb + u, cq = dir ? LRU_NCH - 1 - p : p; LCAR[((size_t)(sd * LRU_NCH + cq)) * 512 + ch] = car; car = a[u] * car + h[u]; } }
    }
}

constexpr int CF_W = 0, CF_B = 63488, CF_G = 65536, CF_LB = 67584;
DI void conformer(const Frame& F, const float* dw_w  , const float* dw_b, const float* ln_g, const float* ln_b) {
    const bf16* P = (const bf16*)(F.ws + WS_U); bf16* Y = (bf16*)(F.ws + WS_H);
    LAS float* W = (LAS float*)(F.lds + CF_W); LAS float* B = (LAS float*)(F.lds + CF_B); LAS float* LG = (LAS float*)(F.lds + CF_G); LAS float* LB = (LAS float*)(F.lds + CF_LB);
    __syncthreads();
    for (int i = F.tid; i < 31 * 512; i += NTHR) W[i] = dw_w[i];
    { B[F.tid] = dw_b[F.tid]; LG[F.tid] = ln_g[F.tid]; LB[F.tid] = ln_b[F.tid]; }
    __syncthreads();
    const int c0 = F.lane * 8;
    for (int task = F.NGW - 1 - F.gw; task < NSEQ * (SEQ / 8); task += F.NGW) {
        const int seq = task / (SEQ / 8), t0 = (task % (SEQ / 8)) * 8; const size_t mrow0 = (size_t)seq * SEQ;
        f32x4 acc[8][2];
        { const f32x4 b0 = *(const LAS f32x4*)(B + c0), b1 = *(const LAS f32x4*)(B + c0 + 4);
#pragma unroll
          for (int tt = 0; tt < 8; ++tt) { acc[tt][0] = b0; acc[tt][1] = b1; } }
        f32x4 ww0[8], ww1[8];
#pragma unroll
        for (int s = 0; s < 8; ++s) { ww0[s] = (f32x4){0.f, 0.f, 0.f, 0.f}; ww1[s] = (f32x4){0.f, 0.f, 0.f, 0.f}; }
#pragma unroll 1
        for (int ib = 0; ib < 40; ib += 8) {
            v4u uw[8];
#pragma unroll
            for (int ii = 0; ii < 8; ++ii) { const int i = ib + ii, t = t0 - 15 + i; uw[ii] = (v4u){0u, 0u, 0u, 0u};
                if (i < 38 && t >= 0 && t < SEQ) uw[ii] = *(const v4u*)(P + (mrow0 + t) * NPC + P_CV + c0); }
#pragma unroll
            for (int ii = 0; ii < 8; ++ii) { const int i = ib + ii;
                ww0[ii] = (f32x4){0.f, 0.f, 0.f, 0.f}; ww1[ii] = (f32x4){0.f, 0.f, 0.f, 0.f};
                if (i <= 30) { ww0[ii] = *(const LAS f32x4*)(W + i * 512 + c0); ww1[ii] = *(const LAS f32x4*)(W + i * 512 + c0 + 4); }
                const f32x4 u0 = (f32x4){bflo(uw[ii].x), bfhi(uw[ii].x), bflo(uw[ii].y), bfhi(uw[ii].y)}, u1 = (f32x4){bflo(uw[ii].z), bfhi(uw[ii].z), bflo(uw[ii].w), bfhi(uw[ii].w)};
#pragma unroll
                for (int tt = 0; tt < 8; ++tt) { acc[tt][0] += ww0[(ii - tt) & 7] * u0; acc[tt][1] += ww1[(ii - tt) & 7] * u1; } }
        }
        const f32x4 g0 = *(const LAS f32x4*)(LG + c0), g1 = *(const LAS f32x4*)(LG + c0 + 4), lb0 = *(const LAS f32x4*)(LB + c0), lb1 = *(const LAS f32x4*)(LB + c0 + 4);
#pragma unroll
        for (int tt = 0; tt < 8; ++tt) {
            float s = (acc[tt][0][0] + acc[tt][0][1]) + (acc[tt][0][2] + acc[tt][0][3]) + (acc[tt][1][0] + acc[tt][1][1]) + (acc[tt][1][2] + acc[tt][1][3]);
            const float mean = wave_sum(s) * (1.0f / 512.0f);
            const f32x4 d0 = acc[tt][0] - mean, d1 = acc[tt][1] - mean;
            float q = (d0[0] * d0[0] + d0[1] * d0[1]) + (d0[2] * d0[2] + d0[3] * d0[3]) + (d1[0] * d1[0] + d1[1] * d1[1]) + (d1[2] * d1[2] + d1[3] * d1[3]);
            const float rstd = __builtin_amdgcn_rsqf(wave_sum(q) * (1.0f / 512.0f) + EPS);
            const f32x4 y0 = d0 * rstd * g0 + lb0, y1 = d1 * rstd * g1 + lb1;
            v4u o; o.x = pk2(silu_f(y0[0]), silu_f(y0[1])); o.y = pk2(silu_f(y0[2]), silu_f(y0[3])); o.z = pk2(silu_f(y1[0]), silu_f(y1[1])); o.w = pk2(silu_f(y1[2]), silu_f(y1[3]));
            *(v4u*)(Y + (mrow0 + t0 + tt) * D + 1536 + c0) = o;
            __builtin_amdgcn_sched_barrier(0); }
    }
}
constexpr int NPH = 3 + NLAYER * 4 * 5;
static inline bool phase_exists(int p) { if (p < 3) return true; const int q = p - 3, it = (q / 5) % 4, slot = q % 5; if (slot == 0) return it == 0 || it == 3; if (slot >= 3) return it == 1; return true; }
#ifndef DUP_MASK
#define DUP_MASK 0
#endif
#ifndef DUP_SUB
#define DUP_SUB 15
#endif
#ifndef G_ALIGN
#define G_ALIGN true
#endif
#ifndef G_SP2
#define G_SP2 true
#endif
#ifndef WGM_BF
#define WGM_BF 8
#endif
#ifndef WGM_UP
#define WGM_UP 8
#endif
#ifndef MK_ONE_LAUNCH
#define MK_ONE_LAUNCH 1
#endif
struct Args { const float* in[28]; float* out; unsigned char* ws; int ph_lo, ph_hi, one_launch, pad; };
DI int opaque_i(int k) { asm volatile("" : "+s"(k)); return k; }
#define IN(k) (args.in[opaque_i(k)])
__global__ void __launch_bounds__(NTHR, 2) fwd_kernel(Args args) {
    extern __shared__ __attribute__((aligned(16))) unsigned char lds_raw[];
#define MKFRAME() Frame F; { int t_ = threadIdx.x; asm volatile("" : "+v"(t_)); unsigned char* w_ = args.ws; asm volatile("" : "+s"(w_)); float* o_ = args.out; asm volatile("" : "+s"(o_)); \
        F.lds = (LAS unsigned char*)lds_raw; F.tid = t_; F.lane = t_ & 63; F.wave = __builtin_amdgcn_readfirstlane(t_ >> 6); \
        F.bid = blockIdx.x; F.G = gridDim.x; F.gw = F.bid * NWAVES + F.wave; F.NGW = F.G * NWAVES; F.out = o_; F.ws = w_; }
    volatile LAS unsigned* MISC = (volatile LAS unsigned*)((LAS unsigned char*)lds_raw + MISC_OFF);
    if (threadIdx.x < 64) MISC[threadIdx.x] = 0u;
    __syncthreads();
    unsigned* ctl = (unsigned*)(args.ws + WS_CTL);
    XcdBarrier bar; bar.bar = ctl + CW_BAR; bar.x = 0; bar.st = nullptr;
    if (args.one_launch) bar = xcd_barrier_post(ctl + CW_BAR, MISC + 8);
    const int lo = args.ph_lo, hi = args.ph_hi;
    bool need_bar = false;
#define RUN(p) (lo <= (p) && (p) < hi)
#define PRE_BAR() do { if (need_bar) xcd_barrier(bar); need_bar = (args.one_launch != 0); } while (0)
#define PREMUL ((const float*)(F.ws + WS_VEC))
#define PREADD (PREMUL + VEC_ELEMS)
#define POSTMUL (PREMUL + 2 * VEC_ELEMS)
#define Hb ((bf16*)(F.ws + WS_H))
#define Ub ((bf16*)(F.ws + WS_U))
#define Gb ((bf16*)(F.ws + WS_G))

    if (RUN(0)) { PRE_BAR(); MKFRAME();
        ProArgs A{IN(2), IN(3), IN(4), IN(8), IN(9), IN(10), IN(11), IN(12), IN(27), IN(18), IN(20), IN(22)};
        prologue_a(F, A); }
    if (RUN(1)) { PRE_BAR(); MKFRAME(); prologue_b(F, IN(5), IN(6), IN(7)); }
    if (RUN(2)) { PRE_BAR(); MKFRAME(); const X16 xn{nullptr, nullptr, 0}; norm_rows<false, 0, 0, true>(F, IN(0), IN(1), xn, xn, F.out, nullptr, Hb, nullptr, PREMUL, PREADD); }

    int dup = 0;
#pragma unroll 1
    for (int li = 0; li < NLAYER * 4; ++li) {
        const int l = li >> 2, it = li & 3, base = 3 + li * 5;
        const bool dp = DUP_MASK != 0 && dup != 0;
#define SLOT_ON(s) (!dp || ((DUP_MASK >> (s)) & 1))
#ifdef SKIP_MIX
        if (it == 1 || it == 2) continue;
#endif
        if ((it == 0 || it == 3) && RUN(base) && SLOT_ON(0)) { PRE_BAR(); MKFRAME();
            const int f = it == 3;
            pg8::Gemm g{Hb, (const bf16*)(F.ws + WS_WUP) + (size_t)(l * 2 + f) * NUP * D, M, NUP, D}; pg8::StaticOrder S; S.init(M, NUP, F.G, F.bid, WGM_UP);
            pg8::EpiSwiGLU E{Ub, DFF};
#if defined(EXP_SAMETILE)
            if (dp) { pg8::SameTileOrder S2; S2.init(M, NUP, F.G, F.bid); pg8::gemm_phase<pg8::EpiSwiGLU, pg8::SameTileOrder, true, true>(F.lds, g, S2, E, F.tid); } else
#endif
            pg8::gemm_phase<pg8::EpiSwiGLU, pg8::StaticOrder, G_ALIGN, G_SP2>(F.lds, g, S, E, F.tid); }
        if (RUN(base + 1) && SLOT_ON(1)) { PRE_BAR(); MKFRAME();
            pg8::Gemm g; pg8::EpiBf16 E;
            if (it == 1) { g = pg8::Gemm{Hb, (const bf16*)(F.ws + WS_WMI) + (size_t)l * NPC * D, M, NPC, D}; E = pg8::EpiBf16{Ub, NPC, 1}; }
            else if (it == 2) { g = pg8::Gemm{Hb, (const bf16*)(F.ws + WS_WMO) + (size_t)l * D * D, M, D, D}; E = pg8::EpiBf16{Gb, D, 0}; }
            else { g = pg8::Gemm{Ub, (const bf16*)(F.ws + WS_WDN) + (size_t)(l * 2 + (it == 3)) * D * DFF, M, D, DFF}; E = pg8::EpiBf16{Gb, D, 0}; }
            pg8::StaticOrder S; S.init(g.M, g.N, F.G, F.bid, WGM_BF);
#if defined(EXP_SAMETILE2)
            if (dp) { pg8::SameTileOrder S2; S2.init(g.M, g.N, F.G, F.bid); pg8::gemm_phase<pg8::EpiBf16, pg8::SameTileOrder, G_ALIGN, G_SP2>(F.lds, g, S2, E, F.tid); } else
#endif
            pg8::gemm_phase<pg8::EpiBf16, pg8::StaticOrder, G_ALIGN, G_SP2>(F.lds, g, S, E, F.tid); }
        if (it == 1) {
            if (RUN(base + 2) && SLOT_ON(2)) { PRE_BAR(); MKFRAME();
                if (!dp || (DUP_SUB & 1)) fourier_a(F);
                if (dp && (DUP_SUB & 16)) gla_g1<1>(F, IN(13) + (size_t)l * 2 * 16 * 256, IN(14) + (size_t)l * 2 * 256);
                if (dp && (DUP_SUB & 64)) gla_g1<3>(F, IN(13) + (size_t)l * 2 * 16 * 256, IN(14) + (size_t)l * 2 * 256);
                if (dp && (DUP_SUB & 32)) gla_g1<2>(F, IN(13) + (size_t)l * 2 * 16 * 256, IN(14) + (size_t)l * 2 * 256);
                if (!dp || (DUP_SUB & 2)) gla_g1(F, IN(13) + (size_t)l * 2 * 16 * 256, IN(14) + (size_t)l * 2 * 256);
                LruArgs LA{IN(16) + (size_t)l * 2 * 4 * 512, IN(17) + (size_t)l * 2 * 512, IN(19) + (size_t)l * 2 * 512, IN(21) + (size_t)l * 2 * 512};
                if (!dp || (DUP_SUB & 4)) lru_pass<false>(F, LA, l);
                __syncthreads();
                if (!dp || (DUP_SUB & 8)) conformer(F, IN(23) + (size_t)l * 31 * 512, IN(24) + (size_t)l * 512, IN(25) + (size_t)l * 512, IN(26) + (size_t)l * 512); }
            if (RUN(base + 3) && SLOT_ON(3)) { PRE_BAR(); MKFRAME();
                if (!dp || (DUP_SUB & 1)) fourier_b(F);
                if (!dp) gla_g2(F);
                lru_carry_scan(F); }
            if (RUN(base + 4) && SLOT_ON(4)) { PRE_BAR(); MKFRAME();
                if (!dp || (DUP_SUB & 2)) gla_g3(F, IN(15) + (size_t)l * 128);
                LruArgs LA{IN(16) + (size_t)l * 2 * 4 * 512, IN(17) + (size_t)l * 2 * 512, IN(19) + (size_t)l * 2 * 512, IN(21) + (size_t)l * 2 * 512};
                if (!dp || (DUP_SUB & 4)) { __syncthreads(); lru_out(F); } }
        } else if (RUN(base + 2) && (!dp || ((DUP_MASK >> 5) & 1))) { PRE_BAR(); MKFRAME();
            const int j = it == 0 ? 0 : (it == 2 ? 1 : 2); const int lj = l * 3 + j;
            const float* pm = POSTMUL + (size_t)lj * NSEQ * D;
            const float* nm = PREMUL + (size_t)(lj + 1) * NSEQ * D; const float* na = PREADD + (size_t)(lj + 1) * NSEQ * D;
            const float ps = dp ? 0.f : 1.f;
            const X16 xa{(bf16*)F.out, (bf16*)F.out + (size_t)X16_SPLIT * D, X16_SPLIT}; const X16 xb{(bf16*)(F.ws + WS_WUP), (bf16*)(F.ws + WS_LS), X16_SPLIT};
            if (li == 0 && !dp) norm_rows<true, 0, 1, true>(F, IN(0), IN(1), xa, xa, F.out, Gb, Hb, pm, nm, na);
            else if (li == NLAYER * 4 - 1) norm_rows<true, 1, 2, false>(F, nullptr, nullptr, xb, xb, F.out, Gb, Hb, pm, nullptr, nullptr, ps);
            else if (li == NLAYER * 4 - 2) norm_rows<true, 1, 1, true>(F, nullptr, nullptr, xa, xb, F.out, Gb, Hb, pm, nm, na, ps);
            else norm_rows<true, 1, 1, true>(F, nullptr, nullptr, xa, xa, F.out, Gb, Hb, pm, nm, na, ps); }
#if defined(EXP_BARS)
        if (dp && args.one_launch) { for (int q = 0; q < EXP_BARS; ++q) xcd_barrier(bar); }
#endif
        if (DUP_MASK != 0) { if (!dp) { dup = 1; --li; } else dup = 0; }
    }
#undef SLOT_ON
#undef RUN
#undef PRE_BAR
}

extern "C" void kernel_launch(void* const* d_in, const int* in_sizes, int n_in, void* d_out, int out_size, void* d_ws, size_t ws_size, hipStream_t stream) {
    static int grid = 0;
    if (grid == 0) {
        if (n_in != 28 || out_size != M * D || ws_size < WS_END) { fprintf(stderr, "kernel_launch: unexpected problem (n_in %d, out %d, ws %zu)\n", n_in, out_size, ws_size); grid = -1; return; }
        int dev = 0, cus = 0;
        if (hipGetDevice(&dev) != hipSuccess || hipDeviceGetAttribute(&cus, hipDeviceAttributeMultiprocessorCount, dev) != hipSuccess) { grid = -1; return; }
        if (hipFuncSetAttribute((const void*)fwd_kernel, hipFuncAttributeMaxDynamicSharedMemorySize, LDS_BYTES) != hipSuccess) { fprintf(stderr, "kernel_launch: hipFuncSetAttribute failed\n"); grid = -1; return; }
        int per_cu = 0;
        if (hipOccupancyMaxActiveBlocksPerMultiprocessor(&per_cu, (const void*)fwd_kernel, NTHR, LDS_BYTES) != hipSuccess || per_cu < 1) { fprintf(stderr, "kernel_launch: occupancy query says %d\n", per_cu); }
        (void)hipGetLastError();
        grid = cus;
    }
    if (grid < 0) return;
    (void)hipMemsetAsync((char*)d_ws + WS_CTL, 0, CTL_ZERO_BYTES, stream);
    Args a{};
    for (int i = 0; i < 28; ++i) a.in[i] = (const float*)d_in[i];
    a.out = (float*)d_out; a.ws = (unsigned char*)d_ws; a.pad = 0;
#if MK_ONE_LAUNCH
    a.ph_lo = 0; a.ph_hi = NPH; a.one_launch = 1;
    hipLaunchKernelGGL(fwd_kernel, dim3(grid), dim3(NTHR), LDS_BYTES, stream, a);
#else
    a.one_launch = 0;
    for (int p = 0; p < NPH; ++p) { if (!phase_exists(p)) continue; a.ph_lo = p; a.ph_hi = p + 1;
        hipLaunchKernelGGL(fwd_kernel, dim3(grid), dim3(NTHR), LDS_BYTES, stream, a); }
#endif
}
```

Measured before the change: 12.77 ms.

## Precompute GLA alpha fragments, base-2 math, batched LN reductions, double-buffered norm rows

Several unrelated micro-optimisations land together. The GLA alpha weights are pre-split into bf16 hi/lo MFMA fragments once in the prologue, scaled by log2(e), so gla_g1 loads ready fragments instead of rebuilding them per item, and it uses exp2/log2 intrinsics. The LRU weights are pre-scaled the same way. The conformer LayerNorm batches the 8 per-token wave reductions so the shuffles interleave, and it drops a scheduling barrier. norm_rows is split into a two-row ping-pong loop with a compile-time lds_vec flag. Shuffles and syncs switch to ds_bpermute and explicit fence+barrier. Reordering the bf16 hi/lo split after scaling can change rounding slightly.

```diff
diff --git a/kernel.hip b/kernel.hip
--- a/kernel.hip
+++ b/kernel.hip
@@ -10,17 +10,17 @@
 typedef unsigned u32x4 __attribute__((ext_vector_type(4)));
 constexpr int BM = 256, BK = 64, HALF = 128, HTB = HALF * BK * 2  , STAGE_BYTES = 8 * HTB, NXCD = 8;
 
-__host__ __device__ __forceinline__ int lds_byte(int r, int c) { const int st = (r >> 4) * 2 + (c >> 5), rr = r & 15, cc = c & 31, ob = rr * 64 + cc * 2; return st * 1024 + (ob ^ (((ob >> 9) & 1) << 5)); }
-__host__ __device__ __forceinline__ void stage_rc(int b, int& R, int& C) { const int st = b / 1024, sb = b % 1024, swz = sb ^ (((sb >> 9) & 1) << 5); R = (st >> 1) * 16 + swz / 64; C = (st & 1) * 32 + (swz % 64) / 2; }
-__host__ __device__ __forceinline__ int perm32(int rho) { const int n = rho >> 4, i = rho & 15; return 8 * (i >> 2) + 4 * n + (i & 3); }
+__device__ __forceinline__ int lds_byte(int r, int c) { const int st = (r >> 4) * 2 + (c >> 5), rr = r & 15, cc = c & 31, ob = rr * 64 + cc * 2; return st * 1024 + (ob ^ (((ob >> 9) & 1) << 5)); }
+__device__ __forceinline__ void stage_rc(int b, int& R, int& C) { const int st = b / 1024, sb = b % 1024, swz = sb ^ (((sb >> 9) & 1) << 5); R = (st >> 1) * 16 + swz / 64; C = (st & 1) * 32 + (swz % 64) / 2; }
+__device__ __forceinline__ int perm32(int rho) { const int n = rho >> 4, i = rho & 15; return 8 * (i >> 2) + 4 * n + (i & 3); }
 
 struct Unit { int pm, pn; };
 struct Gemm { const bf16_t* A; const bf16_t* Bt; int M, N, K; };
 
 struct StaticOrder {
     int nM, nN, nwg, G, c, WGM;
-    __host__ __device__ void init(int M, int N, int G_, int c_, int wgm = 8) { nM = M / BM; nN = N / BM; nwg = nM * nN; G = G_; c = c_; WGM = wgm; }
-    __host__ __device__ bool next(int i, Unit& u) const {
+    __device__ __forceinline__ void init(int M, int N, int G_, int c_, int wgm = 8) { nM = M / BM; nN = N / BM; nwg = nM * nN; G = G_; c = c_; WGM = wgm; }
+    __device__ __forceinline__ bool next(int i, Unit& u) const {
         const long L = (long)i * G + c; if (L >= nwg) return false;
         int wgid = (int)L; { const int q = nwg / NXCD, r = nwg % NXCD, xcd = wgid % NXCD, off = wgid / NXCD; wgid = (xcd < r ? xcd * (q + 1) : r * (q + 1) + (xcd - r) * q) + off; }
         const int nig = WGM * nN, gid = wgid / nig, fm = gid * WGM, gsz = (nM - fm) < WGM ? (nM - fm) : WGM;
@@ -31,7 +31,7 @@
 };
 
 struct SameTileOrder : StaticOrder {
-    __host__ __device__ bool next(int i, Unit& u) const { const bool ok = StaticOrder::next(i, u); u.pm = 0; u.pn = 0; return ok; }
+    __device__ __forceinline__ bool next(int i, Unit& u) const { const bool ok = StaticOrder::next(i, u); u.pm = 0; u.pn = 0; return ok; }
 };
 typedef __bf16 bf16v2_t __attribute__((ext_vector_type(2))); typedef float f32x2_t __attribute__((ext_vector_type(2)));
 __device__ __forceinline__ unsigned cvt_pk_bf16(float lo, float hi) { const f32x2_t v = {lo, hi}; const bf16v2_t b = __builtin_convertvector(v, bf16v2_t); return __builtin_bit_cast(unsigned, b); }
@@ -225,7 +225,7 @@
 constexpr size_t WS_VEC = 1 * MiB;
 constexpr size_t VEC_ELEMS = (size_t)NLAYER * 3 * NSEQ * D;
 constexpr size_t WS_SMALL = 2 * MiB;
-constexpr size_t SM_W1 = 0, SM_W2 = 64 * 1024, SM_WAT = 256 * 1024, SM_WXT = 512 * 1024, SM_SPT = 768 * 1024;
+constexpr size_t SM_W1 = 0, SM_W2 = 64 * 1024, SM_WAT = 256 * 1024, SM_WXT = 512 * 1024, SM_SPT = 768 * 1024, SM_WAF = 800 * 1024;
 constexpr size_t WS_WUP = 3 * MiB;
 constexpr size_t WS_WDN = 179 * MiB;
 constexpr size_t WS_WMI = 267 * MiB;
@@ -263,9 +263,13 @@
 typedef short bf16x8 __attribute__((ext_vector_type(8)));
 #define LDS_WAIT() asm volatile("s_waitcnt lgkmcnt(0)" ::: "memory")
 #define LDS_BARRIER() do { asm volatile("s_waitcnt lgkmcnt(0)" ::: "memory"); __builtin_amdgcn_s_barrier(); asm volatile("" ::: "memory"); } while (0)
-DI float bflo(unsigned w) { return __uint_as_float(w << 16); }
-DI float bfhi(unsigned w) { return __uint_as_float(w & 0xffff0000u); }
-DI float bf1(bf16 b) { return __uint_as_float((unsigned)b << 16); }
+DI float u2f(unsigned x) { return __builtin_bit_cast(float, x); }
+DI float shfl_f(float v, int src) { return __builtin_bit_cast(float, __builtin_amdgcn_ds_bpermute(src << 2, __builtin_bit_cast(int, v))); }
+DI float shfl_xor_f(float v, int m) { const int self = (int)__builtin_amdgcn_mbcnt_hi(~0u, __builtin_amdgcn_mbcnt_lo(~0u, 0u)); return shfl_f(v, self ^ m); }
+DI void sync_threads() { __builtin_amdgcn_fence(__ATOMIC_RELEASE, "workgroup"); __builtin_amdgcn_s_barrier(); __builtin_amdgcn_fence(__ATOMIC_ACQUIRE, "workgroup"); }
+DI float bflo(unsigned w) { return u2f(w << 16); }
+DI float bfhi(unsigned w) { return u2f(w & 0xffff0000u); }
+DI float bf1(bf16 b) { return u2f((unsigned)b << 16); }
 typedef __bf16 bf16v2 __attribute__((ext_vector_type(2)));
 DI unsigned pk2(float lo, float hi) { const f32x2 v = {lo, hi}; const bf16v2 b = __builtin_convertvector(v, bf16v2); return __builtin_bit_cast(unsigned, b); }
 DI bf16 f2bf(float f) { return (bf16)(pk2(f, 0.f) & 0xffffu); }
@@ -275,7 +279,7 @@
 DI float logsigmoid_f(float z) { return fminf(z, 0.f) - __logf(1.0f + __expf(-fabsf(z))); }
 DI float wave_sum(float v) {
 #pragma unroll
-    for (int o = 1; o < 64; o <<= 1) v += __shfl_xor(v, o);
+    for (int o = 1; o < 64; o <<= 1) v += shfl_xor_f(v, o);
     return v;
 }
 DI f32x4 mfma16(bf16x8 a, bf16x8 b, f32x4 c) { return __builtin_amdgcn_mfma_f32_16x16x32_bf16(a, b, c, 0, 0, 0); }
@@ -323,7 +327,7 @@
 }
 __device__ __forceinline__ void xcd_barrier(const XcdBarrier& b) {
     asm volatile("s_waitcnt vmcnt(0)" ::: "memory");
-    __syncthreads();
+    sync_threads();
     if (threadIdx.x == 0) {
         unsigned* bar = b.bar;
         __builtin_amdgcn_s_waitcnt(0);
@@ -347,7 +351,7 @@
             asm volatile("s_waitcnt vmcnt(0)" ::: "memory");
         }
     }
-    __syncthreads();
+    sync_threads();
 }
 
 struct Frame {
@@ -377,7 +381,7 @@
     if (n < 3616) { const int j = n - 3104; return P_CV + 256 * (j / 128) + (j % 128); }
     { const int j = n - 3616; return P_CV + 256 * (j / 128) + 128 + (j % 128); }
 }
-struct ProArgs { const float *c_prompt, *c_sample, *w_ada, *w1in, *w1out, *w2in, *w2out, *wmi, *wmo, *lru_wa, *lru_wx, *lru_lam; };
+struct ProArgs { const float *c_prompt, *c_sample, *w_ada, *w1in, *w1out, *w2in, *w2out, *wmi, *wmo, *lru_wa, *lru_wx, *lru_lam, *gla_wa; };
 DI void prologue_a(const Frame& F, const ProArgs& A) {
     unsigned char* ws = F.ws;
     LAS float* scr = (LAS float*)(F.lds + F.wave * 8704);
@@ -385,7 +389,7 @@
     LAS float* ctab = (LAS float*)(F.lds + 69632 + 40960);
     for (int i = F.tid; i < NSEQ * D; i += NTHR) { const float c = i < D ? A.c_prompt[i] : A.c_sample[i - D]; sc[i] = silu_f(c); }
     if (F.tid < 128) ctab[F.tid] = __builtin_amdgcn_cosf((float)F.tid * (1.0f / 128.0f)) * 0.08838834764831845f;
-    __syncthreads();
+    sync_threads();
     constexpr int I_UP = (D / 64) * (NUP / 32), I_DN = (DFF / 64) * (D / 32), I_MI = (D / 64) * ((MIW - 512) / 32), I_MO = (D / 64) * (D / 32), I_FOLD = 32 * (2 * NZ / 32), I_PAD = NPC - P_PAD, I_MOD = MOD_KS * (NADA / 256);
     constexpr int I_LAYER = 2 * I_UP + 2 * I_DN + I_MI + I_MO + I_FOLD + I_PAD + I_MOD;
     for (int it = F.gw; it < NLAYER * I_LAYER; it += F.NGW) {
@@ -462,9 +466,17 @@
     bf16* WAT = (bf16*)(ws + WS_SMALL + SM_WAT); bf16* WXT = (bf16*)(ws + WS_SMALL + SM_WXT);
     for (int i = gt; i < NLAYER * 2 * 8 * 4096; i += NGT) {
         const int mat = i >> 12, j = (i >> 6) & 63, ii = i & 63; const size_t src = (size_t)mat * 4096 + ii * 64 + j;
-        WAT[i] = f2bf(A.lru_wa[src]); WXT[i] = f2bf(A.lru_wx[src]); }
+        WAT[i] = f2bf(-1.4426950408889634f * A.lru_wa[src]); WXT[i] = f2bf(-1.4426950408889634f * A.lru_wx[src]); }
     float* SPT = (float*)(ws + WS_SMALL + SM_SPT);
     for (int i = gt; i < NLAYER * 2 * 512; i += NGT) SPT[i] = log1pf(__expf(-A.lru_lam[i]));
+    v4u* WAF = (v4u*)(ws + WS_SMALL + SM_WAF);
+    for (int i = gt; i < NLAYER * 2 * 4 * 4 * 2 * 64; i += NGT) { const int ln = i & 63, hl = (i >> 6) & 1, ct = (i >> 7) & 3, h = (i >> 9) & 3, dir = (i >> 11) & 1, l = i >> 12;
+        const int c = 16 * ct + (ln & 15), qd = ln >> 4; float w[8];
+#pragma unroll
+        for (int j = 0; j < 8; ++j) w[j] = qd < 2 ? 1.4426950408889634f * A.gla_wa[(((size_t)l * 2 + dir) * 16 + 8 * qd + j) * 256 + h * 64 + c] : 0.f;
+        v4u hw; hw.x = pk2(w[0], w[1]); hw.y = pk2(w[2], w[3]); hw.z = pk2(w[4], w[5]); hw.w = pk2(w[6], w[7]);
+        if (hl) { hw = (v4u){pk2(w[0] - bflo(hw.x), w[1] - bfhi(hw.x)), pk2(w[2] - bflo(hw.y), w[3] - bfhi(hw.y)), pk2(w[4] - bflo(hw.z), w[5] - bfhi(hw.z)), pk2(w[6] - bflo(hw.w), w[7] - bfhi(hw.w))}; }
+        WAF[i] = hw; }
 }
 DI void prologue_b(const Frame& F, const float* b_ada, const float* g_pre, const float* g_post) {
     const float* modp = (const float*)(F.ws + WS_MODP);
@@ -496,22 +508,10 @@
 #pragma unroll
         for (int j = 0; j < 4; ++j) I.g[j] = *(const v4u*)(Gs + (size_t)m * D + 8 * lane + 512 * j); }
 }
-template <bool HAS_G, int XIN, int XOUT, bool WRITE_H>
-DI void norm_rows(const Frame& F, const float* xp, const float* xs, const X16 xi, const X16 xo, float* out, const bf16* Gs, bf16* H, const float* postmul, const float* premul, const float* preadd, const float pscale = 1.0f) {
+template <bool HAS_G, int XIN, int XOUT, bool WRITE_H, bool lds_vec>
+DI void norm_row(const Frame& F, const NormIn<HAS_G, XIN>& cu, int m, int s, const X16& xo, float* out, bf16* H, const float* postmul, const float* premul, const float* preadd, const float pscale) {
     LAS float* VPM = (LAS float*)F.lds; LAS float* VNM = VPM + D; LAS float* VNA = VNM + D;
-    const bool lds_vec = (SEQ % F.NGW) == 0; int s_staged = -1;
-    NormIn<HAS_G, XIN> nx;
-    if (F.gw < M) norm_load<HAS_G, XIN>(nx, F.gw, F.lane, xp, xs, xi, Gs);
-#pragma unroll 1
-    for (int m = F.gw; m < M; m += F.NGW) {
-        const int s = m / SEQ;
-        const NormIn<HAS_G, XIN> cu = nx;
-        if (m + F.NGW < M) norm_load<HAS_G, XIN>(nx, m + F.NGW, F.lane, xp, xs, xi, Gs);
-        if (lds_vec && s != s_staged) {
-            LDS_BARRIER();
-            for (int i = F.tid; i < D / 4; i += NTHR) { if (HAS_G) *(LAS f32x4*)(VPM + 4 * i) = *(const f32x4*)(postmul + (size_t)s * D + 4 * i);
-                if (WRITE_H) { *(LAS f32x4*)(VNM + 4 * i) = *(const f32x4*)(premul + (size_t)s * D + 4 * i); *(LAS f32x4*)(VNA + 4 * i) = *(const f32x4*)(preadd + (size_t)s * D + 4 * i); } }
-            LDS_BARRIER(); s_staged = s; }
+    {
         f32x4 x[4][2];
 #pragma unroll
         for (int j = 0; j < 4; ++j) {
@@ -555,6 +555,32 @@
         }
     }
 }
+template <bool HAS_G, int XIN, int XOUT, bool WRITE_H, bool lds_vec>
+DI void norm_rows_impl(const Frame& F, const float* xp, const float* xs, const X16 xi, const X16 xo, float* out, const bf16* Gs, bf16* H, const float* postmul, const float* premul, const float* preadd, const float pscale) {
+    LAS float* VPM = (LAS float*)F.lds; LAS float* VNM = VPM + D; LAS float* VNA = VNM + D;
+    int s_staged = -1;
+    NormIn<HAS_G, XIN> ra, rb;
+    if (F.gw < M) norm_load<HAS_G, XIN>(ra, F.gw, F.lane, xp, xs, xi, Gs);
+#pragma unroll 1
+    for (int m = F.gw; m < M; m += 2 * F.NGW) {
+#pragma unroll
+        for (int half = 0; half < 2; ++half) { const int mm = m + half * F.NGW; if (mm >= M) break;
+            const int s = mm / SEQ;
+            if (mm + F.NGW < M) { if (half == 0) norm_load<HAS_G, XIN>(rb, mm + F.NGW, F.lane, xp, xs, xi, Gs); else norm_load<HAS_G, XIN>(ra, mm + F.NGW, F.lane, xp, xs, xi, Gs); }
+            if (lds_vec && s != s_staged) {
+                LDS_BARRIER();
+                for (int i = F.tid; i < D / 4; i += NTHR) { if (HAS_G) *(LAS f32x4*)(VPM + 4 * i) = *(const f32x4*)(postmul + (size_t)s * D + 4 * i);
+                    if (WRITE_H) { *(LAS f32x4*)(VNM + 4 * i) = *(const f32x4*)(premul + (size_t)s * D + 4 * i); *(LAS f32x4*)(VNA + 4 * i) = *(const f32x4*)(preadd + (size_t)s * D + 4 * i); } }
+                LDS_BARRIER(); s_staged = s; }
+            if (half == 0) norm_row<HAS_G, XIN, XOUT, WRITE_H, lds_vec>(F, ra, mm, s, xo, out, H, postmul, premul, preadd, pscale);
+            else norm_row<HAS_G, XIN, XOUT, WRITE_H, lds_vec>(F, rb, mm, s, xo, out, H, postmul, premul, preadd, pscale); }
+    }
+}
+template <bool HAS_G, int XIN, int XOUT, bool WRITE_H>
+DI void norm_rows(const Frame& F, const float* xp, const float* xs, const X16 xi, const X16 xo, float* out, const bf16* Gs, bf16* H, const float* postmul, const float* premul, const float* preadd, const float pscale = 1.0f) {
+    if ((SEQ % F.NGW) == 0) norm_rows_impl<HAS_G, XIN, XOUT, WRITE_H, true>(F, xp, xs, xi, xo, out, Gs, H, postmul, premul, preadd, pscale);
+    else norm_rows_impl<HAS_G, XIN, XOUT, WRITE_H, false>(F, xp, xs, xi, xo, out, Gs, H, postmul, premul, preadd, pscale);
+}
 DI void stage_matrix(const Frame& F, const bf16* src, int rows, int cols, int pitch_bytes) {
     const int per_row = cols / 8;
     for (int i = F.tid; i < rows * per_row; i += NTHR) { const int r = i / per_row, c = i % per_row;
@@ -562,9 +588,9 @@
 }
 DI void fourier_a(const Frame& F) {
     const bf16* P = (const bf16*)(F.ws + WS_U); bf16* FT = (bf16*)(F.ws + WS_FT);
-    __syncthreads();
+    sync_threads();
     stage_matrix(F, (const bf16*)(F.ws + WS_SMALL + SM_W1), 128, 128, 272);
-    __syncthreads();
+    sync_threads();
     const int l15 = F.lane & 15, quad = F.lane >> 4;
     constexpr int NSL = NZ / 32;
     for (int task = F.gw; task < NSEQ * 128 * NSL; task += F.NGW) {
@@ -597,9 +623,9 @@
 }
 DI void fourier_b(const Frame& F) {
     const bf16* FT = (const bf16*)(F.ws + WS_FT); bf16* Y = (bf16*)(F.ws + WS_H);
-    __syncthreads();
+    sync_threads();
     stage_matrix(F, (const bf16*)(F.ws + WS_SMALL + SM_W2), 128, 256, 528);
-    __syncthreads();
+    sync_threads();
     const int l15 = F.lane & 15, quad = F.lane >> 4;
     constexpr int NSL = NZ / 32;
     for (int task = F.gw; task < NSEQ * 64 * NSL; task += F.NGW) {
@@ -636,8 +662,9 @@
 constexpr int G1W_REG = 16384;
 DI int g1w_img(int c, int t, int u) { return c * 128 + (((t ^ ((c >> 1) & 3)) << 2) + u) * 8; }
 DI int g1w_vimg(int row, int blk) { return row * 256 + ((blk ^ (row & 7)) << 5); }
+DI float ls2(float zl) { return (fminf(zl, 0.f) - __builtin_amdgcn_logf(1.0f + __builtin_amdgcn_exp2f(-fabsf(zl)))) * (1.0f / 16.0f); }
 template <int VAR = 0>
-DI void gla_g1(const Frame& F, const float* w_alpha  , const float* b_alpha  ) {
+DI void gla_g1(const Frame& F, const v4u* w_alpha  , const float* b_alpha  ) {
     const bf16* P = (const bf16*)(F.ws + WS_U); bf16* OI = (bf16*)(F.ws + WS_OI); bf16* LS = (bf16*)(F.ws + WS_LS); bf16* QD = (bf16*)(F.ws + WS_QD); float* DD = (float*)(F.ws + WS_DD);
     constexpr int NITEM = NSEQ * 4 * 128 * 2;
     LDS_BARRIER();
@@ -658,14 +685,9 @@
             const v4u a = *(const v4u*)(row + P_AL + dir * 16 + 8 * (quad & 1)); al[t] = quad < 2 ? a : (v4u){0u, 0u, 0u, 0u}; }
         f32x4 z[4][4];
         {   bf16x8 wh[4], wl[4]; float ba[4];
-#pragma unroll
-            for (int ct = 0; ct < 4; ++ct) { const int c = 16 * ct + l15; float w[8];
-#pragma unroll
-                for (int j = 0; j < 8; ++j) { const float v = w_alpha[(dir * 16 + 8 * (quad & 1) + j) * 256 + h * 64 + c]; w[j] = quad < 2 ? v : 0.f; }
-                v4u hw, lw;
-                hw.x = pk2(w[0], w[1]); hw.y = pk2(w[2], w[3]); hw.z = pk2(w[4], w[5]); hw.w = pk2(w[6], w[7]);
-                lw.x = pk2(w[0] - bflo(hw.x), w[1] - bfhi(hw.x)); lw.y = pk2(w[2] - bflo(hw.y), w[3] - bfhi(hw.y)); lw.z = pk2(w[4] - bflo(hw.z), w[5] - bfhi(hw.z)); lw.w = pk2(w[6] - bflo(hw.w), w[7] - bfhi(hw.w));
-                wh[ct] = mk8(hw); wl[ct] = mk8(lw); ba[ct] = b_alpha[dir * 256 + h * 64 + c]; }
+            const v4u* wf = w_alpha + (size_t)((dir * 4 + h) * 4) * 2 * 64 + lane_;
+#pragma unroll
+            for (int ct = 0; ct < 4; ++ct) { wh[ct] = mk8(wf[(ct * 2) * 64]); wl[ct] = mk8(wf[(ct * 2 + 1) * 64]); ba[ct] = 1.4426950408889634f * b_alpha[dir * 256 + h * 64 + 16 * ct + l15]; }
 #pragma unroll
             for (int t = 0; t < 4; ++t)
 #pragma unroll
@@ -682,13 +704,13 @@
         for (int t = 0; t < 4; ++t)
 #pragma unroll
             for (int ct = 0; ct < 4; ++ct) { const f32x4 zz = z[t][ct];
-                const float p0 = logsigmoid_f(zz[0]) * (1.0f / 16.0f), p1 = p0 + logsigmoid_f(zz[1]) * (1.0f / 16.0f), p2 = p1 + logsigmoid_f(zz[2]) * (1.0f / 16.0f), p3 = p2 + logsigmoid_f(zz[3]) * (1.0f / 16.0f);
-                const float s0 = __shfl(p3, l15), s1 = __shfl(p3, l15 + 16), s2 = __shfl(p3, l15 + 32), s3 = __shfl(p3, l15 + 48);
+                const float p0 = ls2(zz[0]), p1 = p0 + ls2(zz[1]), p2 = p1 + ls2(zz[2]), p3 = p2 + ls2(zz[3]);
+                const float s0 = shfl_f(p3, l15), s1 = shfl_f(p3, l15 + 16), s2 = shfl_f(p3, l15 + 32), s3 = shfl_f(p3, l15 + 48);
                 const float base = run[ct] + ((quad > 0 ? s0 : 0.f) + (quad > 1 ? s1 : 0.f) + (quad > 2 ? s2 : 0.f));
                 z[t][ct] = (f32x4){base + p0, base + p1, base + p2, base + p3}; run[ct] += (s0 + s1) + (s2 + s3); }
         float dtot[4];
 #pragma unroll
-        for (int ct = 0; ct < 4; ++ct) dtot[ct] = __expf(run[ct]);
+        for (int ct = 0; ct < 4; ++ct) dtot[ct] = __builtin_amdgcn_exp2f(run[ct]);
         if (quad == 0) {
 #pragma unroll
             for (int ct = 0; ct < 4; ++ct) DD[(size_t)item * 64 + 16 * ct + l15] = dtot[ct]; }
@@ -700,9 +722,7 @@
                 const f32x4 qc = mfma16(mk8(qa[t][ct >> 1]), sel[ct & 1], zero), kc = mfma16(mk8(ka[t][ct >> 1]), sel[ct & 1], zero);
                 float qt[4], kt[4];
 #pragma unroll
-                for (int r = 0; r < 4; ++r) { const float e1 = __expf(z[t][ct][r] - run[ct]), e2 = __builtin_amdgcn_rcpf(e1); qt[r] = qc[r] * 0.125f * e1; kt[r] = kc[r] * e2;
-                    const int tau = 16 * t + 4 * quad + r, trow = dir ? 63 - tau : tau;
-                    QD[((size_t)dir * M + m0 + trow) * 256 + h * 64 + 16 * ct + l15] = f2bf(qt[r] * dtot[ct]); }
+                for (int r = 0; r < 4; ++r) { const float e1 = __builtin_amdgcn_exp2f(z[t][ct][r] - run[ct]), e2 = __builtin_amdgcn_rcpf(e1); qt[r] = qc[r] * 0.125f * e1; kt[r] = kc[r] * e2; }
                 const v2u qp = (v2u){pk2(qt[0], qt[1]), pk2(qt[2], qt[3])}, kp = (v2u){pk2(kt[0], kt[1]), pk2(kt[2], kt[3])};
                 ktr[t][ct] = kp; const int off = g1w_img(16 * ct + l15, t, quad);
                 *(LAS v2u*)(W + off) = kp; *(LAS v2u*)(W + 8192 + off) = qp; }
@@ -720,7 +740,8 @@
 #pragma unroll
             for (int ti = 0; ti < 4; ++ti) { bf16x8 qf[2]; f32x4 sc[4];
 #pragma unroll
-                for (int kk = 0; kk < 2; ++kk) qf[kk] = mk8(lds_tr16(W + 8192 + g1w_img(32 * kk + 4 * quad + q4, ti, p4)), lds_tr16(W + 8192 + g1w_img(32 * kk + 16 + 4 * quad + q4, ti, p4)));
+                for (int kk = 0; kk < 2; ++kk) { qf[kk] = mk8(lds_tr16(W + 8192 + g1w_img(32 * kk + 4 * quad + q4, ti, p4)), lds_tr16(W + 8192 + g1w_img(32 * kk + 16 + 4 * quad + q4, ti, p4)));
+                    *(v4u*)(QD + ((((size_t)item * 4 + ti) * 2 + kk) * 64 + lane_) * 8) = __builtin_bit_cast(v4u, qf[kk]); }
 #pragma unroll
                 for (int si = 0; si < 4; ++si) { sc[si] = (f32x4){0.f, 0.f, 0.f, 0.f};
                     if (si <= ti) { sc[si] = mfma16(kf[si][0], qf[0], sc[si]); sc[si] = mfma16(kf[si][1], qf[1], sc[si]);
@@ -763,51 +784,61 @@
                 w[u] = *(const v2u*)(LS + item * 8192 + e); dv[u] = *(const f32x4*)(DD + item * 64 + cc); }
 #pragma unroll
             for (int u = 0; u < 8; ++u) { const int st = sb + u, cn = dir ? 127 - st : st; const size_t item = ((size_t)sh * 128 + cn) * 2 + dir;
-                *(v2u*)(LS + item * 8192 + e) = (v2u){pk2(S[0], S[1]), pk2(S[2], S[3])};
-                S = dv[u] * S + (f32x4){bflo(w[u].x), bfhi(w[u].x), bflo(w[u].y), bfhi(w[u].y)}; }
+                const f32x4 dS = dv[u] * S;
+                *(v2u*)(LS + item * 8192 + e) = (v2u){pk2(dS[0], dS[1]), pk2(dS[2], dS[3])};
+                S = dS + (f32x4){bflo(w[u].x), bfhi(w[u].x), bflo(w[u].y), bfhi(w[u].y)}; }
         }
     }
 }
 DI void gla_g3(const Frame& F, const float* norm_g  ) {
     const bf16* P = (const bf16*)(F.ws + WS_U); const bf16* OI = (const bf16*)(F.ws + WS_OI); const bf16* LS = (const bf16*)(F.ws + WS_LS); const bf16* QD = (const bf16*)(F.ws + WS_QD); bf16* Y = (bf16*)(F.ws + WS_H);
-    const int l15 = F.lane & 15, quad = F.lane >> 4;
-    for (int task = F.gw; task < NSEQ * 4 * 128 * 4; task += F.NGW) {
-        const int ti = task & 3, cn = (task >> 2) & 127, h = (task >> 9) & 3, seq = task >> 11;
-        const size_t m = (size_t)seq * SEQ + cn * 64 + ti * 16 + l15;
+#pragma unroll 1
+    for (int task = F.NGW - 1 - F.gw; task < NSEQ * 4 * 128 * 2; task += F.NGW) {
+        int lane_ = F.lane; asm volatile("" : "+v"(lane_));
+        const int l15 = lane_ & 15, quad = lane_ >> 4;
+        const int tp = task & 1, cn = (task >> 1) & 127, h = (task >> 8) & 3, seq = task >> 10;
         const size_t item0 = ((size_t)(seq * 4 + h) * 128 + cn) * 2;
-        v2u oa[8], ob[8], og[8], qf[2][2][2], sf[8][2][2];
-#pragma unroll
-        for (int dt = 0; dt < 8; ++dt) { oa[dt] = *(const v2u*)(OI + ((item0 * 4 + ti) * 8 + dt) * 256 + F.lane * 4); ob[dt] = *(const v2u*)(OI + (((item0 + 1) * 4 + (3 - ti)) * 8 + dt) * 256 + (quad * 16 + 15 - l15) * 4);
-            og[dt] = *(const v2u*)(P + m * NPC + P_OG + h * 128 + dt * 16 + quad * 4); }
-#pragma unroll
-        for (int dir = 0; dir < 2; ++dir) { const bf16* qd = QD + ((size_t)dir * M + m) * 256 + h * 64 + quad * 4;
-#pragma unroll
-            for (int kk = 0; kk < 2; ++kk) { qf[dir][kk][0] = *(const v2u*)(qd + kk * 32); qf[dir][kk][1] = *(const v2u*)(qd + kk * 32 + 16); } }
-        f32x4 acc[8];
-#pragma unroll
-        for (int dir = 0; dir < 2; ++dir) { const bf16* ls = LS + (item0 + dir) * 8192 + F.lane * 4;
+        f32x4 acc[2][8];
+        {   v2u oa[2][8], ob[2][8];
+#pragma unroll
+            for (int u = 0; u < 2; ++u) { const int ti = 2 * tp + u;
+#pragma unroll
+                for (int dt = 0; dt < 8; ++dt) { oa[u][dt] = *(const v2u*)(OI + ((item0 * 4 + ti) * 8 + dt) * 256 + lane_ * 4); ob[u][dt] = *(const v2u*)(OI + (((item0 + 1) * 4 + (3 - ti)) * 8 + dt) * 256 + (quad * 16 + 15 - l15) * 4); } }
+#pragma unroll
+            for (int u = 0; u < 2; ++u)
+#pragma unroll
+                for (int dt = 0; dt < 8; ++dt) acc[u][dt] = (f32x4){bflo(oa[u][dt].x) + bflo(ob[u][dt].x), bfhi(oa[u][dt].x) + bfhi(ob[u][dt].x), bflo(oa[u][dt].y) + bflo(ob[u][dt].y), bfhi(oa[u][dt].y) + bfhi(ob[u][dt].y)}; }
+#pragma unroll
+        for (int dir = 0; dir < 2; ++dir) { const bf16* ls = LS + (item0 + dir) * 8192 + lane_ * 4;
+            v2u sf[8][2][2]; bf16x8 bq[2][2];
 #pragma unroll
             for (int dt = 0; dt < 8; ++dt)
 #pragma unroll
                 for (int kk = 0; kk < 2; ++kk) { sf[dt][kk][0] = *(const v2u*)(ls + (dt * 4 + 2 * kk) * 256); sf[dt][kk][1] = *(const v2u*)(ls + (dt * 4 + 2 * kk + 1) * 256); }
+#pragma unroll
+            for (int u = 0; u < 2; ++u) { const int ti = 2 * tp + u; const bf16* qd = QD + (((item0 + dir) * 4 + (dir ? 3 - ti : ti)) * 2 * 64 + (dir ? quad * 16 + 15 - l15 : lane_)) * 8;
+#pragma unroll
+                for (int kk = 0; kk < 2; ++kk) bq[u][kk] = mk8(*(const v4u*)(qd + kk * 512)); }
             __builtin_amdgcn_sched_barrier(0);
-            if (dir == 0) {
-#pragma unroll
-                for (int dt = 0; dt < 8; ++dt) acc[dt] = (f32x4){bflo(oa[dt].x) + bflo(ob[dt].x), bfhi(oa[dt].x) + bfhi(ob[dt].x), bflo(oa[dt].y) + bflo(ob[dt].y), bfhi(oa[dt].y) + bfhi(ob[dt].y)}; }
-#pragma unroll
-            for (int kk = 0; kk < 2; ++kk) { const bf16x8 bq = mk8(qf[dir][kk][0], qf[dir][kk][1]);
-#pragma unroll
-                for (int dt = 0; dt < 8; ++dt) acc[dt] = mfma16(mk8(sf[dt][kk][0], sf[dt][kk][1]), bq, acc[dt]); }
+#pragma unroll
+            for (int kk = 0; kk < 2; ++kk)
+#pragma unroll
+                for (int dt = 0; dt < 8; ++dt) { const bf16x8 s = mk8(sf[dt][kk][0], sf[dt][kk][1]); acc[0][dt] = mfma16(s, bq[0][kk], acc[0][dt]); acc[1][dt] = mfma16(s, bq[1][kk], acc[1][dt]); }
             __builtin_amdgcn_sched_barrier(0); }
-        float ss = 0.f;
-#pragma unroll
-        for (int dt = 0; dt < 8; ++dt) ss += (acc[dt][0] * acc[dt][0] + acc[dt][1] * acc[dt][1]) + (acc[dt][2] * acc[dt][2] + acc[dt][3] * acc[dt][3]);
-        ss += __shfl_xor(ss, 16); ss += __shfl_xor(ss, 32);
-        const float rinv = __builtin_amdgcn_rsqf(ss * (1.0f / 128.0f) + EPS);
-#pragma unroll
-        for (int dt = 0; dt < 8; ++dt) { const v2u g = og[dt]; const f32x4 ng = *(const f32x4*)(norm_g + dt * 16 + quad * 4);
-            const float y0 = acc[dt][0] * rinv * ng[0] * bflo(g.x), y1 = acc[dt][1] * rinv * ng[1] * bfhi(g.x), y2 = acc[dt][2] * rinv * ng[2] * bflo(g.y), y3 = acc[dt][3] * rinv * ng[3] * bfhi(g.y);
-            *(v2u*)(Y + m * D + 512 + h * 128 + dt * 16 + quad * 4) = (v2u){pk2(y0, y1), pk2(y2, y3)}; }
+#pragma unroll
+        for (int u = 0; u < 2; ++u) { const int ti = 2 * tp + u; const size_t m = (size_t)seq * SEQ + cn * 64 + ti * 16 + l15;
+            v2u og[8];
+#pragma unroll
+            for (int dt = 0; dt < 8; ++dt) og[dt] = *(const v2u*)(P + m * NPC + P_OG + h * 128 + dt * 16 + quad * 4);
+            float ss = 0.f;
+#pragma unroll
+            for (int dt = 0; dt < 8; ++dt) ss += (acc[u][dt][0] * acc[u][dt][0] + acc[u][dt][1] * acc[u][dt][1]) + (acc[u][dt][2] * acc[u][dt][2] + acc[u][dt][3] * acc[u][dt][3]);
+            ss += shfl_xor_f(ss, 16); ss += shfl_xor_f(ss, 32);
+            const float rinv = __builtin_amdgcn_rsqf(ss * (1.0f / 128.0f) + EPS);
+#pragma unroll
+            for (int dt = 0; dt < 8; ++dt) { const v2u g = og[dt]; const f32x4 ng = *(const f32x4*)(norm_g + dt * 16 + quad * 4);
+                const float y0 = acc[u][dt][0] * rinv * ng[0] * bflo(g.x), y1 = acc[u][dt][1] * rinv * ng[1] * bfhi(g.x), y2 = acc[u][dt][2] * rinv * ng[2] * bflo(g.y), y3 = acc[u][dt][3] * rinv * ng[3] * bfhi(g.y);
+                *(v2u*)(Y + m * D + 512 + h * 128 + dt * 16 + quad * 4) = (v2u){pk2(y0, y1), pk2(y2, y3)}; } }
     }
 }
 
@@ -816,16 +847,21 @@
 constexpr size_t LRU_AU_OFF = (size_t)M * D / 2;
 constexpr size_t LCAR_OFF = (size_t)NSEQ * 2 * LRU_NCH * 2 * 512;
 struct LruArgs { const float *conv_w, *conv_b, *b_a, *b_x; };
-template <bool PASS2>
+template <bool PASS2, int VAR = 0>
 DI void lru_pass(const Frame& F, const LruArgs& A, int layer) {
     const bf16* P = (const bf16*)(F.ws + WS_U); bf16* Y = (bf16*)(F.ws + WS_H); float* LSUM = (float*)(F.ws + WS_LSUM); unsigned* AU = (unsigned*)(F.out + LRU_AU_OFF);
     const bf16* WAT = (const bf16*)(F.ws + WS_SMALL + SM_WAT); const bf16* WXT = (const bf16*)(F.ws + WS_SMALL + SM_WXT); const float* SPT = (const float*)(F.ws + WS_SMALL + SM_SPT) + layer * 1024;
     LAS float* CW = (LAS float*)(F.lds + LR_CW); LAS float* CB = (LAS float*)(F.lds + LR_CB);
-    __syncthreads();
+    sync_threads();
     for (int i = F.tid; i < 2 * 4 * 512; i += NTHR) CW[i] = A.conv_w[i];
     for (int i = F.tid; i < 2 * 512; i += NTHR) CB[i] = A.conv_b[i];
-    __syncthreads();
+    sync_threads();
     const int l15 = F.lane & 15, quad = F.lane >> 4;
+    bf16x8 idf[2];
+#pragma unroll
+    for (int e = 0; e < 2; ++e) { const int ee = e * 16 + l15 - quad * 8; v4u idw;
+        idw.x = (ee == 0 ? 0x3f80u : 0u) | (ee == 1 ? 0x3f800000u : 0u); idw.y = (ee == 2 ? 0x3f80u : 0u) | (ee == 3 ? 0x3f800000u : 0u);
+        idw.z = (ee == 4 ? 0x3f80u : 0u) | (ee == 5 ? 0x3f800000u : 0u); idw.w = (ee == 6 ? 0x3f80u : 0u) | (ee == 7 ? 0x3f800000u : 0u); idf[e] = mk8(idw); }
     for (int task = F.gw; task < NSEQ * LRU_NCH * 8; task += F.NGW) {
         const int blk = task & 7, cq = (task >> 3) & (LRU_NCH - 1), seq = task >> 10;
         const int t0 = cq * 64; const size_t mrow0 = (size_t)seq * SEQ;
@@ -843,7 +879,7 @@
                 for (int kk = 0; kk < 2; ++kk) wa[jt][kk] = *(const bf16x8*)(WAT + wb + (jt * 16 + l15) * 64 + kk * 32 + quad * 8);
             float ba[4], bx[4], sp[4];
 #pragma unroll
-            for (int jt = 0; jt < 4; ++jt) { const int ch = dir * 512 + blk * 64 + jt * 16 + l15; ba[jt] = A.b_a[ch]; bx[jt] = A.b_x[ch]; sp[jt] = -8.0f * SPT[ch]; }
+            for (int jt = 0; jt < 4; ++jt) { const int ch = dir * 512 + blk * 64 + jt * 16 + l15; ba[jt] = -1.4426950408889634f * A.b_a[ch]; bx[jt] = -1.4426950408889634f * A.b_x[ch]; sp[jt] = -8.0f * 1.4426950408889634f * SPT[ch]; }
             float carry[4], atot[4];
 #pragma unroll
             for (int jt = 0; jt < 4; ++jt) { carry[jt] = 0.f; atot[jt] = 1.f; }
@@ -853,27 +889,29 @@
                 for (int jt = 0; jt < 4; ++jt) carry[jt] = cp[jt * 16];
             }
             v4u xr[2][4], xn[2][4];
-            { const int tt0 = dir ? 3 : 0, tq = t0 + tt0 * 16 + l15;
+            const int lrow = dir ? 15 - l15 : l15;
+            { const int tt0 = dir ? 3 : 0, tq = t0 + tt0 * 16 + lrow;
 #pragma unroll
               for (int kk = 0; kk < 2; ++kk)
 #pragma unroll
-                  for (int k = 0; k < 4; ++k) { const int tr = dir ? tq + 3 - k : tq - 3 + k; xr[kk][k] = (v4u){0u, 0u, 0u, 0u};
-                      if (tr >= 0 && tr < SEQ) xr[kk][k] = *(const v4u*)(P + (mrow0 + tr) * NPC + P_RI + blk * 64 + kk * 32 + quad * 8); } }
-#pragma unroll 1
+                  for (int k = 0; k < 4; ++k) { const int tr = dir ? tq + 3 - k : tq - 3 + k; const bool in = tr >= 0 && tr < SEQ;
+                      const v4u v = *(const v4u*)(P + (mrow0 + (in ? tr : 0)) * NPC + P_RI + blk * 64 + kk * 32 + quad * 8); xr[kk][k] = v; } }
+#pragma unroll
             for (int ts = 0; ts < 4; ++ts) {
-                const int tt = dir ? 3 - ts : ts, tb = t0 + tt * 16, t = tb + l15;
-                if (ts < 3) { const int tqn = t0 + (dir ? 2 - ts : ts + 1) * 16 + l15;
+                const int tt = dir ? 3 - ts : ts, tb = t0 + tt * 16, t = tb + lrow;
+                if (ts < 3) { const int tqn = t0 + (dir ? 2 - ts : ts + 1) * 16 + lrow;
 #pragma unroll
                     for (int kk = 0; kk < 2; ++kk)
 #pragma unroll
-                        for (int k = 0; k < 4; ++k) { const int tr = dir ? tqn + 3 - k : tqn - 3 + k; xn[kk][k] = (v4u){0u, 0u, 0u, 0u};
-                            if (tr >= 0 && tr < SEQ) xn[kk][k] = *(const v4u*)(P + (mrow0 + tr) * NPC + P_RI + blk * 64 + kk * 32 + quad * 8); } }
+                        for (int k = 0; k < 4; ++k) { const int tr = dir ? tqn + 3 - k : tqn - 3 + k; const bool in = tr >= 0 && tr < SEQ;
+                            const v4u v = *(const v4u*)(P + (mrow0 + (in ? tr : 0)) * NPC + P_RI + blk * 64 + kk * 32 + quad * 8); xn[kk][k] = v; } }
                 bf16x8 af[2];
 #pragma unroll
                 for (int kk = 0; kk < 2; ++kk) { const int chb = blk * 64 + kk * 32 + quad * 8;
                     f32x4 x0 = *(const LAS f32x4*)(CB + dir * 512 + chb), x1 = *(const LAS f32x4*)(CB + dir * 512 + chb + 4);
 #pragma unroll
-                    for (int k = 0; k < 4; ++k) { const v4u w = xr[kk][k];
+                    for (int k = 0; k < 4; ++k) { const int tr = dir ? t + 3 - k : t - 3 + k; const unsigned mk = (tr >= 0 && tr < SEQ) ? 0xffffffffu : 0u;
+                        const v4u w = xr[kk][k] & (v4u){mk, mk, mk, mk};
                         const f32x4 w0 = *(const LAS f32x4*)(CW + (dir * 4 + k) * 512 + chb), w1 = *(const LAS f32x4*)(CW + (dir * 4 + k) * 512 + chb + 4);
                         x0 += w0 * (f32x4){bflo(w.x), bfhi(w.x), bflo(w.y), bfhi(w.y)}; x1 += w1 * (f32x4){bflo(w.z), bfhi(w.z), bflo(w.w), bfhi(w.w)}; }
                     af[kk] = mk8((v4u){pk2(x0[0], x0[1]), pk2(x0[2], x0[3]), pk2(x1[0], x1[1]), pk2(x1[2], x1[3])}); }
@@ -883,22 +921,19 @@
 #pragma unroll
                     for (int kk = 0; kk < 2; ++kk) { const int row = jt * 16 + l15, off = row * 128 + (((kk * 4 + quad) ^ (row & 7)) << 4);
                         ga = mfma16(af[kk], wa[jt][kk], ga); gx = mfma16(af[kk], *(const LAS bf16x8*)(ww + off), gx); }
-                    const int ee = (jt & 1) * 16 + l15 - quad * 8; v4u idw;
-                    idw.x = (ee == 0 ? 0x3f80u : 0u) | (ee == 1 ? 0x3f800000u : 0u); idw.y = (ee == 2 ? 0x3f80u : 0u) | (ee == 3 ? 0x3f800000u : 0u);
-                    idw.z = (ee == 4 ? 0x3f80u : 0u) | (ee == 5 ? 0x3f800000u : 0u); idw.w = (ee == 6 ? 0x3f80u : 0u) | (ee == 7 ? 0x3f800000u : 0u);
-                    const f32x4 xi = mfma16(af[jt >> 1], mk8(idw), (f32x4){0.f, 0.f, 0.f, 0.f});
+                    const f32x4 xi = mfma16(af[jt >> 1], idf[jt & 1], (f32x4){0.f, 0.f, 0.f, 0.f});
                     float av[4], uv[4], lav[4];
 #pragma unroll
-                    for (int r = 0; r < 4; ++r) { const float rg = sigm(ga[r] + ba[jt]), ig = sigm(gx[r] + bx[jt]); const float la = rg * sp[jt];
-                        lav[r] = la; av[r] = __expf(la); uv[r] = __builtin_amdgcn_sqrtf(fmaxf(1.0f - av[r] * av[r], 0.f)) * (ig * xi[r]); }
-                    if (!PASS2) *(v4u*)(AU + ((((size_t)(task * 2 + dir) * 4 + tt) * 4 + jt) * 64 + F.lane) * 4) = (v4u){pk2(lav[0], lav[1]), pk2(lav[2], lav[3]), pk2(uv[0], uv[1]), pk2(uv[2], uv[3])};
+                    for (int r = 0; r < 4; ++r) { const float rg = VAR == 3 ? ga[r] + ba[jt] : __builtin_amdgcn_rcpf(1.0f + __builtin_amdgcn_exp2f(ga[r] + ba[jt])), ig = VAR == 3 ? gx[r] + bx[jt] : __builtin_amdgcn_rcpf(1.0f + __builtin_amdgcn_exp2f(gx[r] + bx[jt])); const float la = rg * sp[jt];
+                        lav[r] = la; av[r] = VAR == 3 ? la : __builtin_amdgcn_exp2f(la); uv[r] = __builtin_amdgcn_sqrtf(fmaxf(1.0f - av[r] * av[r], 0.f)) * (ig * xi[r]); }
+                    if (!PASS2 && (VAR != 1 || lav[0] == 1.2345f)) __builtin_nontemporal_store((v4u){pk2(lav[0], lav[1]), pk2(lav[2], lav[3]), pk2(uv[0], uv[1]), pk2(uv[2], uv[3])}, (v4u*)(AU + ((((size_t)(task * 2 + dir) * 4 + tt) * 4 + jt) * 64 + F.lane) * 4));
                     float pp[4], hh[4]; float pa = 1.f, hl = 0.f;
 #pragma unroll
-                    for (int i = 0; i < 4; ++i) { const int r = dir ? 3 - i : i; hl = av[r] * hl + uv[r]; pa *= av[r]; pp[r] = pa; hh[r] = hl; }
+                    for (int r = 0; r < 4; ++r) { hl = av[r] * hl + uv[r]; pa *= av[r]; pp[r] = pa; hh[r] = hl; }
                     float cin = carry[jt], tout = carry[jt], ptile = 1.f;
 #pragma unroll
-                    for (int i = 0; i < 4; ++i) { const int q = dir ? 3 - i : i; const float qa = __shfl(pa, l15 + 16 * q), qh = __shfl(hl, l15 + 16 * q);
-                        const bool before = dir ? (q > quad) : (q < quad); if (before) cin = qa * cin + qh; tout = qa * tout + qh; ptile *= qa; }
+                    for (int q = 0; q < 4; ++q) { const float qa = VAR == 2 ? pa : shfl_f(pa, l15 + 16 * q), qh = VAR == 2 ? hl : shfl_f(hl, l15 + 16 * q);
+                        if (q < quad) cin = qa * cin + qh; tout = qa * tout + qh; ptile *= qa; }
                     carry[jt] = tout; atot[jt] *= ptile;
                     if (jt == 1) __builtin_amdgcn_sched_barrier(0);
                     if (PASS2) {
@@ -927,7 +962,7 @@
 #pragma unroll
                     for (int k = 0; k < 4; ++k) xr[kk][k] = xn[kk][k];
             }
-            if (!PASS2 && quad == 0) { float* s = LSUM + ((size_t)((seq * 2 + dir) * LRU_NCH + cq) * 2) * 512 + blk * 64 + l15;
+            if (!PASS2 && quad == 0 && (VAR == 0 || VAR == 1 || carry[0] == 1.2345f)) { float* s = LSUM + ((size_t)((seq * 2 + dir) * LRU_NCH + cq) * 2) * 512 + blk * 64 + l15;
 #pragma unroll
                 for (int jt = 0; jt < 4; ++jt) { s[jt * 16] = atot[jt]; s[512 + jt * 16] = carry[jt]; } }
         }
@@ -941,7 +976,8 @@
     for (int task = F.gw; task < NSEQ * LRU_NCH * 8; task += F.NGW) {
         const int blk = task & 7, cq = (task >> 3) & (LRU_NCH - 1), seq = task >> 10;
         const int t0 = cq * 64; const size_t mrow0 = (size_t)seq * SEQ;
-#pragma unroll 1
+        v4u hf[4][2];
+#pragma unroll
         for (int dir = 0; dir < 2; ++dir) {
             float carry[4];
             { const float* cp = LSUM + LCAR_OFF + ((size_t)((seq * 2 + dir) * LRU_NCH + cq)) * 512 + blk * 64 + l15;
@@ -951,12 +987,12 @@
             { const int tt0 = dir ? 3 : 0;
 #pragma unroll
               for (int jt = 0; jt < 4; ++jt) cur[jt] = *(const v4u*)(AU + ((((size_t)(task * 2 + dir) * 4 + tt0) * 4 + jt) * 64 + F.lane) * 4); }
-#pragma unroll 1
+#pragma unroll
             for (int ts = 0; ts < 4; ++ts) {
                 const int tt = dir ? 3 - ts : ts, tb = t0 + tt * 16;
                 const int tok = F.lane >> 2, part = F.lane & 3; bf16* yp = Y + (mrow0 + tb + tok) * D + 1024 + blk * 64 + part * 16;
                 v4u f0 = (v4u){0u, 0u, 0u, 0u}, f1 = f0, g0 = f0, g1 = f0;
-                if (dir == 1) { const bf16* gp = P + (mrow0 + tb + tok) * NPC + P_RG + blk * 64 + part * 16; f0 = *(const v4u*)yp; f1 = *(const v4u*)(yp + 8); g0 = *(const v4u*)gp; g1 = *(const v4u*)(gp + 8); }
+                if (dir == 1) { const bf16* gp = P + (mrow0 + tb + tok) * NPC + P_RG + blk * 64 + part * 16; f0 = hf[tt][0]; f1 = hf[tt][1]; g0 = *(const v4u*)gp; g1 = *(const v4u*)(gp + 8); }
                 if (ts < 3) { const int ttn = dir ? 2 - ts : ts + 1;
 #pragma unroll
                     for (int jt = 0; jt < 4; ++jt) nxt[jt] = *(const v4u*)(AU + ((((size_t)(task * 2 + dir) * 4 + ttn) * 4 + jt) * 64 + F.lane) * 4); }
@@ -964,21 +1000,21 @@
                 for (int jt = 0; jt < 4; ++jt) {
                     const v4u w = cur[jt];
                     float av[4], uv[4];
-                    av[0] = __expf(bflo(w.x)); av[1] = __expf(bfhi(w.x)); av[2] = __expf(bflo(w.y)); av[3] = __expf(bfhi(w.y));
+                    av[0] = __builtin_amdgcn_exp2f(bflo(w.x)); av[1] = __builtin_amdgcn_exp2f(bfhi(w.x)); av[2] = __builtin_amdgcn_exp2f(bflo(w.y)); av[3] = __builtin_amdgcn_exp2f(bfhi(w.y));
                     uv[0] = bflo(w.z); uv[1] = bfhi(w.z); uv[2] = bflo(w.w); uv[3] = bfhi(w.w);
                     float pp[4], hh[4]; float pa = 1.f, hl = 0.f;
 #pragma unroll
-                    for (int i = 0; i < 4; ++i) { const int r = dir ? 3 - i : i; hl = av[r] * hl + uv[r]; pa *= av[r]; pp[r] = pa; hh[r] = hl; }
+                    for (int r = 0; r < 4; ++r) { hl = av[r] * hl + uv[r]; pa *= av[r]; pp[r] = pa; hh[r] = hl; }
                     float cin = carry[jt], tout = carry[jt];
 #pragma unroll
-                    for (int i = 0; i < 4; ++i) { const int q = dir ? 3 - i : i; const float qa = __shfl(pa, l15 + 16 * q), qh = __shfl(hl, l15 + 16 * q);
-                        const bool before = dir ? (q > quad) : (q < quad); if (before) cin = qa * cin + qh; tout = qa * tout + qh; }
+                    for (int q = 0; q < 4; ++q) { const float qa = shfl_f(pa, l15 + 16 * q), qh = shfl_f(hl, l15 + 16 * q);
+                        if (q < quad) cin = qa * cin + qh; tout = qa * tout + qh; }
                     carry[jt] = tout;
 #pragma unroll
-                    for (int r = 0; r < 4; ++r) *(LAS bf16*)(tt_lds + (quad * 4 + r) * 144 + (jt * 16 + l15) * 2) = f2bf(hh[r] + pp[r] * cin);
+                    for (int r = 0; r < 4; ++r) *(LAS bf16*)(tt_lds + (dir ? 15 - (quad * 4 + r) : quad * 4 + r) * 144 + (jt * 16 + l15) * 2) = f2bf(hh[r] + pp[r] * cin);
                 }
                 const v4u t0v = *(const LAS v4u*)(tt_lds + tok * 144 + part * 32), t1v = *(const LAS v4u*)(tt_lds + tok * 144 + part * 32 + 16);
-                if (dir == 0) { *(v4u*)yp = t0v; *(v4u*)(yp + 8) = t1v; }
+                if (dir == 0) { hf[tt][0] = t0v; hf[tt][1] = t1v; }
                 else { v4u o0, o1;
                     o0.x = pk2((bflo(f0.x) + bflo(t0v.x)) * bflo(g0.x), (bfhi(f0.x) + bfhi(t0v.x)) * bfhi(g0.x)); o0.y = pk2((bflo(f0.y) + bflo(t0v.y)) * bflo(g0.y), (bfhi(f0.y) + bfhi(t0v.y)) * bfhi(g0.y));
                     o0.z = pk2((bflo(f0.z) + bflo(t0v.z)) * bflo(g0.z), (bfhi(f0.z) + bfhi(t0v.z)) * bfhi(g0.z)); o0.w = pk2((bflo(f0.w) + bflo(t0v.w)) * bflo(g0.w), (bfhi(f0.w) + bfhi(t0v.w)) * bfhi(g0.w));
@@ -1010,10 +1046,10 @@
 DI void conformer(const Frame& F, const float* dw_w  , const float* dw_b, const float* ln_g, const float* ln_b) {
     const bf16* P = (const bf16*)(F.ws + WS_U); bf16* Y = (bf16*)(F.ws + WS_H);
     LAS float* W = (LAS float*)(F.lds + CF_W); LAS float* B = (LAS float*)(F.lds + CF_B); LAS float* LG = (LAS float*)(F.lds + CF_G); LAS float* LB = (LAS float*)(F.lds + CF_LB);
-    __syncthreads();
+    sync_threads();
     for (int i = F.tid; i < 31 * 512; i += NTHR) W[i] = dw_w[i];
     { B[F.tid] = dw_b[F.tid]; LG[F.tid] = ln_g[F.tid]; LB[F.tid] = ln_b[F.tid]; }
-    __syncthreads();
+    sync_threads();
     const int c0 = F.lane * 8;
     for (int task = F.NGW - 1 - F.gw; task < NSEQ * (SEQ / 8); task += F.NGW) {
         const int seq = task / (SEQ / 8), t0 = (task % (SEQ / 8)) * 8; const size_t mrow0 = (size_t)seq * SEQ;
@@ -1038,18 +1074,32 @@
 #pragma unroll
                 for (int tt = 0; tt < 8; ++tt) { acc[tt][0] += ww0[(ii - tt) & 7] * u0; acc[tt][1] += ww1[(ii - tt) & 7] * u1; } }
         }
+        float mean[8], rstd[8];
+#pragma unroll
+        for (int tt = 0; tt < 8; ++tt) mean[tt] = (acc[tt][0][0] + acc[tt][0][1]) + (acc[tt][0][2] + acc[tt][0][3]) + (acc[tt][1][0] + acc[tt][1][1]) + (acc[tt][1][2] + acc[tt][1][3]);
+#pragma unroll
+        for (int o = 1; o < 64; o <<= 1) { float t[8];
+#pragma unroll
+            for (int tt = 0; tt < 8; ++tt) t[tt] = shfl_xor_f(mean[tt], o);
+#pragma unroll
+            for (int tt = 0; tt < 8; ++tt) mean[tt] += t[tt]; }
+#pragma unroll
+        for (int tt = 0; tt < 8; ++tt) { mean[tt] *= (1.0f / 512.0f); const f32x4 d0 = acc[tt][0] - mean[tt], d1 = acc[tt][1] - mean[tt];
+            rstd[tt] = (d0[0] * d0[0] + d0[1] * d0[1]) + (d0[2] * d0[2] + d0[3] * d0[3]) + (d1[0] * d1[0] + d1[1] * d1[1]) + (d1[2] * d1[2] + d1[3] * d1[3]); }
+#pragma unroll
+        for (int o = 1; o < 64; o <<= 1) { float t[8];
+#pragma unroll
+            for (int tt = 0; tt < 8; ++tt) t[tt] = shfl_xor_f(rstd[tt], o);
+#pragma unroll
+            for (int tt = 0; tt < 8; ++tt) rstd[tt] += t[tt]; }
         const f32x4 g0 = *(const LAS f32x4*)(LG + c0), g1 = *(const LAS f32x4*)(LG + c0 + 4), lb0 = *(const LAS f32x4*)(LB + c0), lb1 = *(const LAS f32x4*)(LB + c0 + 4);
 #pragma unroll
         for (int tt = 0; tt < 8; ++tt) {
-            float s = (acc[tt][0][0] + acc[tt][0][1]) + (acc[tt][0][2] + acc[tt][0][3]) + (acc[tt][1][0] + acc[tt][1][1]) + (acc[tt][1][2] + acc[tt][1][3]);
-            const float mean = wave_sum(s) * (1.0f / 512.0f);
-            const f32x4 d0 = acc[tt][0] - mean, d1 = acc[tt][1] - mean;
-            float q = (d0[0] * d0[0] + d0[1] * d0[1]) + (d0[2] * d0[2] + d0[3] * d0[3]) + (d1[0] * d1[0] + d1[1] * d1[1]) + (d1[2] * d1[2] + d1[3] * d1[3]);
-            const float rstd = __builtin_amdgcn_rsqf(wave_sum(q) * (1.0f / 512.0f) + EPS);
-            const f32x4 y0 = d0 * rstd * g0 + lb0, y1 = d1 * rstd * g1 + lb1;
+            const float rs = __builtin_amdgcn_rsqf(rstd[tt] * (1.0f / 512.0f) + EPS);
+            const f32x4 d0 = acc[tt][0] - mean[tt], d1 = acc[tt][1] - mean[tt];
+            const f32x4 y0 = d0 * rs * g0 + lb0, y1 = d1 * rs * g1 + lb1;
             v4u o; o.x = pk2(silu_f(y0[0]), silu_f(y0[1])); o.y = pk2(silu_f(y0[2]), silu_f(y0[3])); o.z = pk2(silu_f(y1[0]), silu_f(y1[1])); o.w = pk2(silu_f(y1[2]), silu_f(y1[3]));
-            *(v4u*)(Y + (mrow0 + t0 + tt) * D + 1536 + c0) = o;
-            __builtin_amdgcn_sched_barrier(0); }
+            *(v4u*)(Y + (mrow0 + t0 + tt) * D + 1536 + c0) = o; }
     }
 }
 constexpr int NPH = 3 + NLAYER * 4 * 5;
@@ -1085,7 +1135,7 @@
         F.bid = blockIdx.x; F.G = gridDim.x; F.gw = F.bid * NWAVES + F.wave; F.NGW = F.G * NWAVES; F.out = o_; F.ws = w_; }
     volatile LAS unsigned* MISC = (volatile LAS unsigned*)((LAS unsigned char*)lds_raw + MISC_OFF);
     if (threadIdx.x < 64) MISC[threadIdx.x] = 0u;
-    __syncthreads();
+    sync_threads();
     unsigned* ctl = (unsigned*)(args.ws + WS_CTL);
     XcdBarrier bar; bar.bar = ctl + CW_BAR; bar.x = 0; bar.st = nullptr;
     if (args.one_launch) bar = xcd_barrier_post(ctl + CW_BAR, MISC + 8);
@@ -1101,7 +1151,7 @@
 #define Gb ((bf16*)(F.ws + WS_G))
 
     if (RUN(0)) { PRE_BAR(); MKFRAME();
-        ProArgs A{IN(2), IN(3), IN(4), IN(8), IN(9), IN(10), IN(11), IN(12), IN(27), IN(18), IN(20), IN(22)};
+        ProArgs A{IN(2), IN(3), IN(4), IN(8), IN(9), IN(10), IN(11), IN(12), IN(27), IN(18), IN(20), IN(22), IN(13)};
         prologue_a(F, A); }
     if (RUN(1)) { PRE_BAR(); MKFRAME(); prologue_b(F, IN(5), IN(6), IN(7)); }
     if (RUN(2)) { PRE_BAR(); MKFRAME(); const X16 xn{nullptr, nullptr, 0}; norm_rows<false, 0, 0, true>(F, IN(0), IN(1), xn, xn, F.out, nullptr, Hb, nullptr, PREMUL, PREADD); }
@@ -1136,13 +1186,16 @@
         if (it == 1) {
             if (RUN(base + 2) && SLOT_ON(2)) { PRE_BAR(); MKFRAME();
                 if (!dp || (DUP_SUB & 1)) fourier_a(F);
-                if (dp && (DUP_SUB & 16)) gla_g1<1>(F, IN(13) + (size_t)l * 2 * 16 * 256, IN(14) + (size_t)l * 2 * 256);
-                if (dp && (DUP_SUB & 64)) gla_g1<3>(F, IN(13) + (size_t)l * 2 * 16 * 256, IN(14) + (size_t)l * 2 * 256);
-                if (dp && (DUP_SUB & 32)) gla_g1<2>(F, IN(13) + (size_t)l * 2 * 16 * 256, IN(14) + (size_t)l * 2 * 256);
-                if (!dp || (DUP_SUB & 2)) gla_g1(F, IN(13) + (size_t)l * 2 * 16 * 256, IN(14) + (size_t)l * 2 * 256);
+                if (dp && (DUP_SUB & 16)) gla_g1<1>(F, (const v4u*)(F.ws + WS_SMALL + SM_WAF) + (size_t)l * 2 * 4 * 4 * 2 * 64, IN(14) + (size_t)l * 2 * 256);
+                if (dp && (DUP_SUB & 64)) gla_g1<3>(F, (const v4u*)(F.ws + WS_SMALL + SM_WAF) + (size_t)l * 2 * 4 * 4 * 2 * 64, IN(14) + (size_t)l * 2 * 256);
+                if (dp && (DUP_SUB & 32)) gla_g1<2>(F, (const v4u*)(F.ws + WS_SMALL + SM_WAF) + (size_t)l * 2 * 4 * 4 * 2 * 64, IN(14) + (size_t)l * 2 * 256);
+                if (!dp || (DUP_SUB & 2)) gla_g1(F, (const v4u*)(F.ws + WS_SMALL + SM_WAF) + (size_t)l * 2 * 4 * 4 * 2 * 64, IN(14) + (size_t)l * 2 * 256);
                 LruArgs LA{IN(16) + (size_t)l * 2 * 4 * 512, IN(17) + (size_t)l * 2 * 512, IN(19) + (size_t)l * 2 * 512, IN(21) + (size_t)l * 2 * 512};
                 if (!dp || (DUP_SUB & 4)) lru_pass<false>(F, LA, l);
-                __syncthreads();
+                if (dp && (DUP_SUB & 128)) lru_pass<false, 1>(F, LA, l);
+                if (dp && (DUP_SUB & 256)) lru_pass<false, 2>(F, LA, l);
+                if (dp && (DUP_SUB & 512)) lru_pass<false, 3>(F, LA, l);
+                sync_threads();
                 if (!dp || (DUP_SUB & 8)) conformer(F, IN(23) + (size_t)l * 31 * 512, IN(24) + (size_t)l * 512, IN(25) + (size_t)l * 512, IN(26) + (size_t)l * 512); }
             if (RUN(base + 3) && SLOT_ON(3)) { PRE_BAR(); MKFRAME();
                 if (!dp || (DUP_SUB & 1)) fourier_b(F);
@@ -1151,7 +1204,7 @@
             if (RUN(base + 4) && SLOT_ON(4)) { PRE_BAR(); MKFRAME();
                 if (!dp || (DUP_SUB & 2)) gla_g3(F, IN(15) + (size_t)l * 128);
                 LruArgs LA{IN(16) + (size_t)l * 2 * 4 * 512, IN(17) + (size_t)l * 2 * 512, IN(19) + (size_t)l * 2 * 512, IN(21) + (size_t)l * 2 * 512};
-                if (!dp || (DUP_SUB & 4)) { __syncthreads(); lru_out(F); } }
+                if (!dp || (DUP_SUB & 4)) { sync_threads(); lru_out(F); } }
         } else if (RUN(base + 2) && (!dp || ((DUP_MASK >> 5) & 1))) { PRE_BAR(); MKFRAME();
             const int j = it == 0 ? 0 : (it == 2 ? 1 : 2); const int lj = l * 3 + j;
             const float* pm = POSTMUL + (size_t)lj * NSEQ * D;
```

Result: no change. 12.57 ms (-1.5%).
